# Performance work log

Measured on AMD Instinct MI355X. Metric: run time of the kernel, lower is better.

Reference implementation:

```python
"""Hybrid streaming-encoder residual block with Hymba-style parallel head groups.

Inputs:
  x : (BATCH, SEQ, D_MODEL) residual stream
  p : (DEPTH, BATCH, SEQ, 256) per-layer input embeddings
  plus all learned weights (see setup_inputs).
Output: (BATCH, SEQ, D_MODEL).

Per layer i:
  h  = rmsnorm(x)
  z  = h @ W_in  (columns partitioned: MLA q-latent | MLA kv-latent | MLA rope key | diff q | diff k | diff v)
  x += concat[MLA heads (8 x 64), differential-attention heads (4 x 128)] @ W_out
  x += W_down( silu(causal_dwconv3(h2 W_gate)) * (h2 W_up) ),  h2 = rmsnorm(x)
  x += sigmoid(rmsnorm(x) W_pg) * (p[i] W_pp)
All attention uses the block-causal chunk mask (CHUNK frames per chunk).
"""
import math
import jax
import jax.numpy as jnp
from jax import lax

D_MODEL = 1024
BATCH = 4
SEQ = 8192
DEPTH = 1

CHUNK = 64
Q_BLOCK = 128
PLE_DIM = 256
EPS = 1e-6
NEG_INF = -1e30

MLA_HEADS = 8
MLA_Q_RANK = 256
MLA_KV_RANK = 128
MLA_NOPE = 64
MLA_ROPE = 32
MLA_QK = MLA_NOPE + MLA_ROPE
MLA_V = 64
ROPE_THETA = 10000.0

DIFF_HEADS = 4
DIFF_QK = 64
DIFF_V = 2 * DIFF_QK

MIX_WIDTH = MLA_HEADS * MLA_V + DIFF_HEADS * DIFF_V

NUM_BUCKETS = 32
MAX_DISTANCE = 1024

D_FF = 2816
CONV_WIDTH = 3

OFF_Q_LAT = 0
OFF_KV_LAT = OFF_Q_LAT + MLA_Q_RANK
OFF_K_ROPE = OFF_KV_LAT + MLA_KV_RANK
OFF_DIFF_Q = OFF_K_ROPE + MLA_ROPE
OFF_DIFF_K = OFF_DIFF_Q + DIFF_HEADS * 2 * DIFF_QK
OFF_DIFF_V = OFF_DIFF_K + DIFF_HEADS * 2 * DIFF_QK
IN_COLS = OFF_DIFF_V + DIFF_HEADS * DIFF_V


def lambda_init(layer):
    return 0.8 - 0.6 * math.exp(-0.3 * layer)


def rms_norm(x, g):
    xf = x.astype(jnp.float32)
    y = xf * lax.rsqrt(jnp.mean(xf * xf, axis=-1, keepdims=True) + EPS)
    return (y * g.astype(jnp.float32)).astype(x.dtype)


def apply_rope(t, pos):
    half = t.shape[-1] // 2
    inv_freq = ROPE_THETA ** (-jnp.arange(half, dtype=jnp.float32) / half)
    ang = pos.astype(jnp.float32)[:, None] * inv_freq[None, :]
    cos = jnp.cos(ang)[None, :, None, :].astype(t.dtype)
    sin = jnp.sin(ang)[None, :, None, :].astype(t.dtype)
    t1, t2 = t[..., :half], t[..., half:]
    return jnp.concatenate([t1 * cos - t2 * sin, t2 * cos + t1 * sin], axis=-1)


def t5_bucket(rel):
    nb = NUM_BUCKETS // 2
    max_exact = nb // 2
    sign_off = (rel > 0).astype(jnp.int32) * nb
    n = jnp.abs(rel)
    nf = jnp.maximum(n, 1).astype(jnp.float32)
    large = max_exact + (jnp.log(nf / max_exact) / math.log(MAX_DISTANCE / max_exact)
                         * (nb - max_exact)).astype(jnp.int32)
    large = jnp.minimum(large, nb - 1)
    return sign_off + jnp.where(n < max_exact, n, large)


def block_indices(blk, seq):
    q_idx = blk * Q_BLOCK + jnp.arange(Q_BLOCK, dtype=jnp.int32)
    k_idx = jnp.arange(seq, dtype=jnp.int32)
    return q_idx, k_idx


def chunk_allowed(q_idx, k_idx):
    return (k_idx[None, :] // CHUNK) <= (q_idx[:, None] // CHUNK)


def to_blocks(t):
    b, s, h, d = t.shape
    return t.reshape(b, s // Q_BLOCK, Q_BLOCK, h, d).transpose(1, 0, 3, 2, 4)


def from_blocks(t):
    n, b, h, qb, d = t.shape
    return t.transpose(1, 0, 3, 2, 4).reshape(b, n * qb, h, d)


def mla_group(q_lat, kv_lat, k_rope, pos, q_lat_g, w_uq, kv_lat_g, w_ukv, q_g, k_g):
    b, s, _ = q_lat.shape
    q = (rms_norm(q_lat, q_lat_g) @ w_uq).reshape(b, s, MLA_HEADS, MLA_QK)
    kv = (rms_norm(kv_lat, kv_lat_g) @ w_ukv).reshape(b, s, MLA_HEADS, MLA_NOPE + MLA_V)
    k_nope, v = kv[..., :MLA_NOPE], kv[..., MLA_NOPE:]
    k_r = jnp.broadcast_to(k_rope[:, :, None, :], (b, s, MLA_HEADS, MLA_ROPE))
    k = jnp.concatenate([k_nope, k_r], axis=-1)
    q = rms_norm(q, q_g)
    k = rms_norm(k, k_g)
    q = jnp.concatenate([q[..., :MLA_NOPE], apply_rope(q[..., MLA_NOPE:], pos)], axis=-1)
    k = jnp.concatenate([k[..., :MLA_NOPE], apply_rope(k[..., MLA_NOPE:], pos)], axis=-1)
    k_t = k.transpose(0, 2, 1, 3)
    v_t = v.transpose(0, 2, 1, 3)
    scale = MLA_QK ** -0.5

    def one_block(args):
        qb, blk = args
        q_idx, k_idx = block_indices(blk, s)
        allowed = chunk_allowed(q_idx, k_idx)
        logits = jnp.einsum('bhqd,bhkd->bhqk', qb, k_t).astype(jnp.float32) * scale
        logits = jnp.where(allowed[None, None], logits, NEG_INF)
        probs = jax.nn.softmax(logits, axis=-1).astype(v_t.dtype)
        return jnp.einsum('bhqk,bhkd->bhqd', probs, v_t)

    o = lax.map(one_block, (to_blocks(q), jnp.arange(s // Q_BLOCK, dtype=jnp.int32)))
    return from_blocks(o).reshape(b, s, MLA_HEADS * MLA_V)


def diff_group(dq, dk, dv, q_g, k_g, lq1, lk1, lq2, lk2, out_g, rel_bias, lam_init):
    b, s, _ = dq.shape
    q = rms_norm(dq.reshape(b, s, DIFF_HEADS, 2, DIFF_QK), q_g)
    k = rms_norm(dk.reshape(b, s, DIFF_HEADS, 2, DIFF_QK), k_g)
    k_t = k.transpose(0, 2, 3, 1, 4)
    v_t = dv.reshape(b, s, DIFF_HEADS, DIFF_V).transpose(0, 2, 1, 3)
    f32 = jnp.float32
    lam = (jnp.exp(jnp.sum(lq1.astype(f32) * lk1.astype(f32)))
           - jnp.exp(jnp.sum(lq2.astype(f32) * lk2.astype(f32))) + lam_init)
    scale = DIFF_QK ** -0.5
    table = rel_bias.astype(f32)

    def one_block(args):
        qb, blk = args
        qb = qb.reshape(b, DIFF_HEADS, Q_BLOCK, 2, DIFF_QK)
        q_idx, k_idx = block_indices(blk, s)
        allowed = chunk_allowed(q_idx, k_idx)
        bias = table[t5_bucket(k_idx[None, :] - q_idx[:, None])].transpose(2, 0, 1)
        logits = jnp.einsum('bhqmd,bhmkd->bhmqk', qb, k_t).astype(f32) * scale
        logits = logits + bias[None, :, None]
        logits = jnp.where(allowed[None, None, None], logits, NEG_INF)
        probs = jax.nn.softmax(logits, axis=-1)
        attn = (probs[:, :, 0] - lam * probs[:, :, 1]).astype(v_t.dtype)
        return jnp.einsum('bhqk,bhkd->bhqd', attn, v_t)

    qf = q.reshape(b, s, DIFF_HEADS, 2 * DIFF_QK)
    o = lax.map(one_block, (to_blocks(qf), jnp.arange(s // Q_BLOCK, dtype=jnp.int32)))
    o = rms_norm(from_blocks(o), out_g) * (1.0 - lam_init)
    return o.reshape(b, s, DIFF_HEADS * DIFF_V)


def conv_ffn(h, w_gate, w_up, conv_w, conv_b, w_down):
    s = h.shape[1]
    g = h @ w_gate
    gp = jnp.pad(g, ((0, 0), (CONV_WIDTH - 1, 0), (0, 0)))
    conv = conv_b
    for j in range(CONV_WIDTH):
        conv = conv + gp[:, j:j + s, :] * conv_w[j]
    return (jax.nn.silu(conv) * (h @ w_up)) @ w_down


def setup_inputs(seed: int = 0) -> dict:
    key = jax.random.key(seed)
    ks = jax.random.split(key, 28)
    f32 = jnp.float32

    def nrm(k, shape, scale):
        return jax.random.normal(k, shape, dtype=f32) * scale

    def gain(k, shape):
        return 1.0 + 0.1 * jax.random.normal(k, shape, dtype=f32)

    return {
        'x': nrm(ks[0], (BATCH, SEQ, D_MODEL), 1.0),
        'p': nrm(ks[1], (DEPTH, BATCH, SEQ, PLE_DIM), 1.0),
        'attn_norm_g': gain(ks[2], (DEPTH, D_MODEL)),
        'w_in': nrm(ks[3], (DEPTH, D_MODEL, IN_COLS), D_MODEL ** -0.5),
        'q_lat_norm_g': gain(ks[4], (DEPTH, MLA_Q_RANK)),
        'w_uq': nrm(ks[5], (DEPTH, MLA_Q_RANK, MLA_HEADS * MLA_QK), MLA_Q_RANK ** -0.5),
        'kv_lat_norm_g': gain(ks[6], (DEPTH, MLA_KV_RANK)),
        'w_ukv': nrm(ks[7], (DEPTH, MLA_KV_RANK, MLA_HEADS * (MLA_NOPE + MLA_V)), MLA_KV_RANK ** -0.5),
        'mla_q_norm_g': gain(ks[8], (DEPTH, MLA_QK)),
        'mla_k_norm_g': gain(ks[9], (DEPTH, MLA_QK)),
        'diff_q_norm_g': gain(ks[10], (DEPTH, DIFF_QK)),
        'diff_k_norm_g': gain(ks[11], (DEPTH, DIFF_QK)),
        'lambda_q1': nrm(ks[12], (DEPTH, DIFF_QK), 0.1),
        'lambda_k1': nrm(ks[13], (DEPTH, DIFF_QK), 0.1),
        'lambda_q2': nrm(ks[14], (DEPTH, DIFF_QK), 0.1),
        'lambda_k2': nrm(ks[15], (DEPTH, DIFF_QK), 0.1),
        'diff_out_norm_g': gain(ks[16], (DEPTH, DIFF_V)),
        'rel_bias': nrm(ks[17], (NUM_BUCKETS, DIFF_HEADS), 0.5),
        'w_out': nrm(ks[18], (DEPTH, MIX_WIDTH, D_MODEL), MIX_WIDTH ** -0.5),
        'ffn_norm_g': gain(ks[19], (DEPTH, D_MODEL)),
        'w_gate': nrm(ks[20], (DEPTH, D_MODEL, D_FF), D_MODEL ** -0.5),
        'w_up': nrm(ks[21], (DEPTH, D_MODEL, D_FF), D_MODEL ** -0.5),
        'conv_w': nrm(ks[22], (DEPTH, CONV_WIDTH, D_FF), CONV_WIDTH ** -0.5),
        'conv_b': nrm(ks[23], (DEPTH, D_FF), 0.02),
        'w_down': nrm(ks[24], (DEPTH, D_FF, D_MODEL), D_FF ** -0.5),
        'ple_norm_g': gain(ks[25], (DEPTH, D_MODEL)),
        'w_ple_gate': nrm(ks[26], (DEPTH, D_MODEL, D_MODEL), D_MODEL ** -0.5),
        'w_ple_proj': nrm(ks[27], (DEPTH, PLE_DIM, D_MODEL), PLE_DIM ** -0.5),
    }


def reference(x, p, attn_norm_g, w_in, q_lat_norm_g, w_uq, kv_lat_norm_g, w_ukv,
              mla_q_norm_g, mla_k_norm_g, diff_q_norm_g, diff_k_norm_g,
              lambda_q1, lambda_k1, lambda_q2, lambda_k2, diff_out_norm_g, rel_bias,
              w_out, ffn_norm_g, w_gate, w_up, conv_w, conv_b, w_down,
              ple_norm_g, w_ple_gate, w_ple_proj):
    s = x.shape[1]
    pos = jnp.arange(s, dtype=jnp.int32)
    for i in range(DEPTH):
        h = rms_norm(x, attn_norm_g[i])
        z = h @ w_in[i]
        y_mla = mla_group(z[..., OFF_Q_LAT:OFF_KV_LAT], z[..., OFF_KV_LAT:OFF_K_ROPE],
                          z[..., OFF_K_ROPE:OFF_DIFF_Q], pos,
                          q_lat_norm_g[i], w_uq[i], kv_lat_norm_g[i], w_ukv[i],
                          mla_q_norm_g[i], mla_k_norm_g[i])
        y_diff = diff_group(z[..., OFF_DIFF_Q:OFF_DIFF_K], z[..., OFF_DIFF_K:OFF_DIFF_V],
                            z[..., OFF_DIFF_V:IN_COLS],
                            diff_q_norm_g[i], diff_k_norm_g[i],
                            lambda_q1[i], lambda_k1[i], lambda_q2[i], lambda_k2[i],
                            diff_out_norm_g[i], rel_bias, lambda_init(i))
        x = x + jnp.concatenate([y_mla, y_diff], axis=-1) @ w_out[i]
        x = x + conv_ffn(rms_norm(x, ffn_norm_g[i]), w_gate[i], w_up[i], conv_w[i], conv_b[i], w_down[i])
        gate = jax.nn.sigmoid(rms_norm(x, ple_norm_g[i]) @ w_ple_gate[i])
        x = x + gate * (p[i] @ w_ple_proj[i])
    return x
```

## Files before the change

kernel.hip:

```cpp
#include <hip/hip_runtime.h>
#include <cstdio>
#include <cstdint>
#include <cmath>

#define LAS __attribute__((address_space(3)))
#define GAS __attribute__((address_space(1)))
typedef unsigned short bf16_t;
typedef short bf16x8 __attribute__((ext_vector_type(8)));
typedef short s16x4 __attribute__((ext_vector_type(4)));
typedef short s16x8 __attribute__((ext_vector_type(8)));
typedef float f32x2 __attribute__((ext_vector_type(2)));
typedef float f32x4 __attribute__((ext_vector_type(4)));
typedef float f32x16 __attribute__((ext_vector_type(16)));
typedef unsigned u32x2 __attribute__((ext_vector_type(2)));
typedef unsigned u32x4 __attribute__((ext_vector_type(4)));
typedef __bf16 bf16x2_t __attribute__((ext_vector_type(2)));

constexpr int D_MODEL = 1024, BATCH = 4, SEQ = 8192, PLE_DIM = 256, T_TOK = BATCH * SEQ;
constexpr int D_FF = 2816;
constexpr int OFF_Q_LAT = 0, OFF_KV_LAT = 256, OFF_K_ROPE = 384, OFF_DIFF_Q = 416, OFF_DIFF_K = 928, OFF_DIFF_V = 1440, IN_COLS = 1952;
constexpr float EPS = 1e-6f;
constexpr float LOG2E = 1.4426950408889634f;
constexpr int ZLD = 1024;
constexpr int Z_DQ = 512;
__host__ __device__ __forceinline__ size_t kimg(int nch, int bh, int t, int c, int r) { return ((((size_t)bh * (SEQ / 64) + t) * nch + c) * 64 + r) * 8; }
__host__ __device__ __forceinline__ size_t vimg(int nd, int bh, int t, int d0, int ks, int r16, int col) { return ((((size_t)bh * (SEQ / 64) + t) * nd + d0) * 4 + ks) * 512 + r16 * 32 + col; }

__device__ __forceinline__ unsigned cvtpk(float lo, float hi) { f32x2 v = {lo, hi}; bf16x2_t b = __builtin_convertvector(v, bf16x2_t); return __builtin_bit_cast(unsigned, b); }
__device__ __forceinline__ float bf2f(short h) { return __uint_as_float(((unsigned)(unsigned short)h) << 16); }
__device__ __forceinline__ float bflo(unsigned w) { return __uint_as_float(w << 16); }
__device__ __forceinline__ float bfhi(unsigned w) { return __uint_as_float(w & 0xffff0000u); }

namespace pg8 {
constexpr int BM = 256, BK = 64, HALF = 128, HTB = HALF * BK * 2, STAGE_BYTES = 8 * HTB, NXCD = 8, WGM = 8;
__host__ __device__ __forceinline__ int lds_byte(int r, int c) { const int st = (r >> 4) * 2 + (c >> 5), rr = r & 15, cc = c & 31, ob = rr * 64 + cc * 2; return st * 1024 + (ob ^ (((ob >> 9) & 1) << 5)); }
__host__ __device__ __forceinline__ void stage_rc(int b, int& R, int& C) { const int st = b / 1024, sb = b % 1024, swz = sb ^ (((sb >> 9) & 1) << 5); R = (st >> 1) * 16 + swz / 64; C = (st & 1) * 32 + (swz % 64) / 2; }
__host__ __device__ __forceinline__ int perm32(int rho) { const int n = rho >> 4, i = rho & 15; return 8 * (i >> 2) + 4 * n + (i & 3); }

struct Unit { int pm, pn; };
struct Gemm { const bf16_t* A; const bf16_t* Bt; int M, N, K, lda; };

struct StaticOrder {
    int nM, nN, nwg, G, c;
    __host__ __device__ void init(int M, int N, int G_, int c_) { nM = M / BM; nN = N / BM; nwg = nM * nN; G = G_; c = c_; }
    __host__ __device__ bool next(int i, Unit& u) const {
        const long L = (long)i * G + c; if (L >= nwg) return false;
        int wgid = (int)L; { const int q = nwg / NXCD, r = nwg % NXCD, xcd = wgid % NXCD, off = wgid / NXCD; wgid = (xcd < r ? xcd * (q + 1) : r * (q + 1) + (xcd - r) * q) + off; }
        const int nig = WGM * nN, gid = wgid / nig, fm = gid * WGM, gsz = (nM - fm) < WGM ? (nM - fm) : WGM;
        u.pm = fm + ((wgid % nig) % gsz); u.pn = (wgid % nig) / gsz; return true;
    }
};

template <class Epi, class Sched>
__device__ __forceinline__ void gemm_phase(LAS unsigned char* lds, const Gemm g, const Sched& S, const Epi& E) {
    const int tid = threadIdx.x, wid = __builtin_amdgcn_readfirstlane(tid >> 6), lane = tid & 63, wr = wid >> 2, wc = wid & 3, fr = lane & 15, fq = lane >> 4;
    const int K = g.K, nt = K / BK, lda = g.lda;
    unsigned voffA[2], voffB[2];
#pragma unroll
    for (int i = 0; i < 2; ++i) { int R, C; stage_rc(tid * 16 + i * 8192, R, C); const int Rb = (R & ~31) + perm32(R & 31);
        voffA[i] = (unsigned)(R * lda + C) * 2u; voffB[i] = (unsigned)(Rb * K + C) * 2u; }
    const size_t kstep = (size_t)(BK * 2);
    const size_t hstepA = (size_t)HALF * lda * 2, hstepB = (size_t)HALF * K * 2;
    const size_t tstepA = 2 * hstepA, tstepB = 2 * hstepB;
    const unsigned ldsw = (unsigned)wid * 1024u;
    const int aoff = lds_byte(wr * 64 + fr, fq * 8), boff = lds_byte(wc * 32 + fr, fq * 8);
#define PG8_SA(b, h) (((b) * 2 + (h)) * HTB)
#define PG8_SB(b, h) ((4 + (b) * 2 + (h)) * HTB)
#define PG8_STAGE(bufoff, gbase, voff) do { _Pragma("unroll") for (int _i = 0; _i < 2; ++_i) \
        __builtin_amdgcn_global_load_lds((const unsigned*)((const char*)(gbase) + (voff)[_i]), (LAS unsigned*)(lds + (bufoff) + ldsw + _i * 8192), 16, 0, 0); } while (0)
#define PG8_LDA(dst, b, h) do { _Pragma("unroll") for (int m = 0; m < 4; ++m) _Pragma("unroll") for (int k = 0; k < 2; ++k) dst[m][k] = *(const LAS bf16x8*)(lds + PG8_SA(b, h) + aoff + m * 2048 + k * 1024); } while (0)
#define PG8_LDB(dst, b, h) do { _Pragma("unroll") for (int n = 0; n < 2; ++n) _Pragma("unroll") for (int k = 0; k < 2; ++k) dst[n][k] = *(const LAS bf16x8*)(lds + PG8_SB(b, h) + boff + n * 2048 + k * 1024); } while (0)
#define PG8_MMA(ai, bj, At, Bt) do { __builtin_amdgcn_s_setprio(1); _Pragma("unroll") for (int m = 0; m < 4; ++m) _Pragma("unroll") for (int n = 0; n < 2; ++n) _Pragma("unroll") for (int k = 0; k < 2; ++k) \
        acc[ai][bj][m][n] = __builtin_amdgcn_mfma_f32_16x16x32_bf16(Bt[n][k], At[m][k], acc[ai][bj][m][n], 0, 0, 0); __builtin_amdgcn_s_setprio(0); } while (0)
#define PG8_WAIT_V(n) asm volatile("s_waitcnt vmcnt(" #n ")" ::: "memory")
#define PG8_WAIT_L(n) asm volatile("s_waitcnt lgkmcnt(" #n ")" ::: "memory")
#define PG8_BAR __builtin_amdgcn_s_barrier()
#define PG8_SCHED __builtin_amdgcn_sched_barrier(0)
    Unit cur, nxt; int ui = 0;
    if (!S.next(0, cur)) return;
    f32x4 acc[2][2][4][2];
#pragma unroll
    for (int a = 0; a < 2; ++a)
#pragma unroll
        for (int b = 0; b < 2; ++b)
#pragma unroll
            for (int m = 0; m < 4; ++m)
#pragma unroll
                for (int n = 0; n < 2; ++n) acc[a][b][m][n] = (f32x4){0.f, 0.f, 0.f, 0.f};
    bf16x8 At[4][2], B0[2][2], B1[2][2];
    const char* cA = (const char*)g.A + (size_t)cur.pm * tstepA; const char* cB = (const char*)g.Bt + (size_t)cur.pn * tstepB;
    PG8_STAGE(PG8_SB(0, 0), cB, voffB); PG8_STAGE(PG8_SB(0, 1), cB + hstepB, voffB); PG8_STAGE(PG8_SA(0, 0), cA, voffA); PG8_STAGE(PG8_SA(0, 1), cA + hstepA, voffA);
    if (wr == 1) PG8_BAR;
    PG8_WAIT_V(2); PG8_BAR;
    PG8_STAGE(PG8_SB(1, 0), cB + kstep, voffB); PG8_STAGE(PG8_SA(1, 0), cA + kstep, voffA); PG8_STAGE(PG8_SB(1, 1), cB + hstepB + kstep, voffB);
    PG8_WAIT_V(6); PG8_BAR;
    for (;;) {
        const bool has_next = S.next(ui + 1, nxt);
        const char* nA = has_next ? (const char*)g.A + (size_t)nxt.pm * tstepA : cA; const char* nB = has_next ? (const char*)g.Bt + (size_t)nxt.pn * tstepB : cB;
#pragma unroll 1
        for (int t = 0; t < nt; t += 2) {
            const bool last = (t == nt - 2);
            const char* a1 = cA + (size_t)(t + 1) * kstep;
            const char* a2 = last ? nA : cA + (size_t)(t + 2) * kstep; const char* b2 = last ? nB : cB + (size_t)(t + 2) * kstep;
            const char* a3 = a2 + kstep; const char* b3 = b2 + kstep;
            PG8_LDB(B0, 0, 0); PG8_LDB(B1, 0, 1); PG8_SCHED; PG8_LDA(At, 0, 0); PG8_STAGE(PG8_SA(1, 1), a1 + hstepA, voffA);
            PG8_WAIT_V(8); PG8_WAIT_L(0); PG8_BAR; PG8_MMA(0, 0, At, B0); PG8_MMA(0, 1, At, B1); PG8_BAR; PG8_SCHED;
            PG8_LDA(At, 0, 1); PG8_STAGE(PG8_SB(0, 0), b2, voffB); PG8_STAGE(PG8_SB(0, 1), b2 + hstepB, voffB); PG8_STAGE(PG8_SA(0, 0), a2, voffA);
            PG8_WAIT_V(8); PG8_WAIT_L(0); PG8_BAR; PG8_MMA(1, 0, At, B0); PG8_MMA(1, 1, At, B1); PG8_BAR; PG8_SCHED;
            PG8_LDB(B0, 1, 0); PG8_LDB(B1, 1, 1); PG8_SCHED; PG8_LDA(At, 1, 0); PG8_STAGE(PG8_SA(0, 1), a2 + hstepA, voffA);
            PG8_WAIT_V(8); PG8_WAIT_L(0); PG8_BAR; PG8_MMA(0, 0, At, B0); PG8_MMA(0, 1, At, B1); PG8_BAR; PG8_SCHED;
            PG8_LDA(At, 1, 1); PG8_STAGE(PG8_SB(1, 0), b3, voffB); PG8_STAGE(PG8_SB(1, 1), b3 + hstepB, voffB); PG8_STAGE(PG8_SA(1, 0), a3, voffA);
            PG8_WAIT_V(8); PG8_WAIT_L(0); PG8_BAR; PG8_MMA(1, 0, At, B0); PG8_MMA(1, 1, At, B1); PG8_BAR; PG8_SCHED;
        }
        if (wr == 0) PG8_BAR;
        E(acc, cur, wr, wc, fr, fq);
        if (!has_next) break;
#pragma unroll
        for (int a = 0; a < 2; ++a)
#pragma unroll
            for (int b = 0; b < 2; ++b)
#pragma unroll
                for (int m = 0; m < 4; ++m)
#pragma unroll
                    for (int n = 0; n < 2; ++n) acc[a][b][m][n] = (f32x4){0.f, 0.f, 0.f, 0.f};
        cur = nxt; cA = nA; cB = nB; ++ui;
        if (wr == 1) PG8_BAR;
    }
    PG8_WAIT_V(0);
    PG8_BAR;
#undef PG8_SA
#undef PG8_SB
#undef PG8_STAGE
#undef PG8_LDA
#undef PG8_LDB
#undef PG8_MMA
#undef PG8_WAIT_V
#undef PG8_WAIT_L
#undef PG8_BAR
#undef PG8_SCHED
}
}

constexpr int NWAVES_C = 8;
typedef f32x4 AccT[2][2][4][2];
__device__ __forceinline__ u32x4 pack8(const f32x4 a, const f32x4 b) { u32x4 w; w.x = cvtpk(a[0], a[1]); w.y = cvtpk(a[2], a[3]); w.z = cvtpk(b[0], b[1]); w.w = cvtpk(b[2], b[3]); return w; }
__device__ __forceinline__ float sq4(const f32x4 a) { return (a[0] * a[0] + a[1] * a[1]) + (a[2] * a[2] + a[3] * a[3]); }
__device__ __forceinline__ float red_fq(float s) { s += __shfl_xor(s, 16); s += __shfl_xor(s, 32); return s; }

__device__ __forceinline__ void v_piece_store(LAS unsigned char* scr, int fr, int fq, const u32x4 w, bf16_t* piece) {
    *(LAS u32x4*)(scr + fr * 64 + fq * 16) = w;
    asm volatile("" ::: "memory");
    LAS unsigned char* tp = scr + (fq & 1) * 32 + (fr & 3) * 8 + (4 * (fq >> 1) + (fr >> 2)) * 64;
    const s16x4 lo = __builtin_bit_cast(s16x4, __builtin_amdgcn_ds_read_tr16_b64_v4i16((LAS s16x4*)tp)), hh = __builtin_bit_cast(s16x4, __builtin_amdgcn_ds_read_tr16_b64_v4i16((LAS s16x4*)(tp + 512)));
    asm volatile("" ::: "memory");
    *(s16x8*)(piece + (fq * 16 + fr) * 8) = (s16x8){lo[0], lo[1], lo[2], lo[3], hh[0], hh[1], hh[2], hh[3]};
}

struct EpiIn {
    LAS unsigned char* vscr; bf16_t* Z; bf16_t* DKI; bf16_t* DVI; float* SSQ; float* SSKV; float* KRR; float* KRSS; const float* rope; const float* gdq; const float* gdk; const float* gmk;
    __device__ __forceinline__ void operator()(const AccT& acc, const pg8::Unit& u, int wr, int wc, int fr, int fq) const {
        const int pn = u.pn, row0 = u.pm * 256 + wr * 64 + fr;
        if (pn >= 6) {
#pragma unroll
            for (int ai = 0; ai < 2; ++ai)
#pragma unroll
                for (int m = 0; m < 4; ++m) { const int row = row0 + ai * 128 + m * 16, b = row >> 13, sq = row & (SEQ - 1);
#pragma unroll
                    for (int bj = 0; bj < 2; ++bj)
                        v_piece_store(vscr + (wr * 4 + wc) * 1024, fr, fq, pack8(acc[ai][bj][m][0], acc[ai][bj][m][1]), DVI + vimg(4, b * 4 + 2 * (pn - 6) + bj, sq >> 6, wc, m, 0, 0)); }
        } else if (pn == 0) {
#pragma unroll
            for (int ai = 0; ai < 2; ++ai)
#pragma unroll
                for (int m = 0; m < 4; ++m) { const int row = row0 + ai * 128 + m * 16; bf16_t* rp = Z + (size_t)row * ZLD + pn * 256 + wc * 32 + 8 * fq; float s = 0.f;
#pragma unroll
                    for (int bj = 0; bj < 2; ++bj) { *(u32x4*)(rp + bj * 128) = pack8(acc[ai][bj][m][0], acc[ai][bj][m][1]); s += sq4(acc[ai][bj][m][0]) + sq4(acc[ai][bj][m][1]); }
                    if (pn == 0) { s = red_fq(s); if (fq == 0) SSQ[(size_t)row * 4 + wc] = s; } }
        } else if (pn == 1) {
#pragma unroll
            for (int ai = 0; ai < 2; ++ai)
#pragma unroll
                for (int m = 0; m < 4; ++m) { const int row = row0 + ai * 128 + m * 16;
                    *(u32x4*)(Z + (size_t)row * ZLD + 256 + wc * 32 + 8 * fq) = pack8(acc[ai][0][m][0], acc[ai][0][m][1]);
                    float s = red_fq(sq4(acc[ai][0][m][0]) + sq4(acc[ai][0][m][1])); if (fq == 0) SSKV[(size_t)row * 4 + wc] = s;
                    if (wc == 0) {
                        const f32x4 v0 = acc[ai][1][m][0], v1 = acc[ai][1][m][1];
                        float ss = red_fq(sq4(v0) + sq4(v1)); if (fq == 0) KRSS[row] = ss;
                        const f32x4 g0 = *(const f32x4*)(gmk + 64 + 8 * fq), g1 = *(const f32x4*)(gmk + 64 + 8 * fq + 4);
                        const f32x4 a0 = v0 * g0, a1 = v1 * g1;
                        f32x4 b0, b1;
#pragma unroll
                        for (int e = 0; e < 4; ++e) { b0[e] = __shfl_xor(a0[e], 32); b1[e] = __shfl_xor(a1[e], 32); }
                        const int pos = row & (SEQ - 1); const float* rp = rope + (size_t)pos * 32 + 8 * (fq & 1);
                        const f32x4 c0 = *(const f32x4*)(rp), c1 = *(const f32x4*)(rp + 4), s0 = *(const f32x4*)(rp + 16), s1 = *(const f32x4*)(rp + 20);
                        f32x4 o0, o1;
                        if (fq < 2) { o0 = a0 * c0 - b0 * s0; o1 = a1 * c1 - b1 * s1; } else { o0 = a0 * c0 + b0 * s0; o1 = a1 * c1 + b1 * s1; }
                        *(f32x4*)(KRR + (size_t)row * 32 + 8 * fq) = o0; *(f32x4*)(KRR + (size_t)row * 32 + 8 * fq + 4) = o1;
                    } }
        } else {
            const bool isq = pn < 4; const float* g = isq ? gdq : gdk; const float sc = isq ? 0.125f * LOG2E : 1.0f;
            const int G = 4 * ((pn - 2) & 1) + wc; const int colb = Z_DQ + 64 * G + 8 * fq;
            f32x4 gg[2][2];
#pragma unroll
            for (int bj = 0; bj < 2; ++bj) { gg[bj][0] = *(const f32x4*)(g + 32 * bj + 8 * fq) * sc; gg[bj][1] = *(const f32x4*)(g + 32 * bj + 8 * fq + 4) * sc; }
#pragma unroll
            for (int ai = 0; ai < 2; ++ai)
#pragma unroll
                for (int m = 0; m < 4; ++m) { const int row = row0 + ai * 128 + m * 16;
                    float s = (sq4(acc[ai][0][m][0]) + sq4(acc[ai][0][m][1])) + (sq4(acc[ai][1][m][0]) + sq4(acc[ai][1][m][1])); s = red_fq(s);
                    const float r = rsqrtf(s * (1.0f / 64.0f) + EPS);
#pragma unroll
                    for (int bj = 0; bj < 2; ++bj) { const u32x4 w = pack8(acc[ai][bj][m][0] * gg[bj][0] * r, acc[ai][bj][m][1] * gg[bj][1] * r);
                        if (isq) *(u32x4*)(Z + (size_t)row * ZLD + colb + 32 * bj) = w;
                        else *(u32x4*)(DKI + kimg(8, (row >> 13) * 8 + G, (row & (SEQ - 1)) >> 6, 4 * bj + fq, row & 63)) = w; } }
        }
    }
};

template <bool KV> struct EpiUp {
    LAS unsigned char* vscr; bf16_t* QR; bf16_t* KM; bf16_t* VM; const float* SSQ; const float* SSKV; const float* KRR; const float* KRSS; const float* gmk;
    __device__ __forceinline__ void operator()(const AccT& acc, const pg8::Unit& u, int wr, int wc, int fr, int fq) const {
        const int pn = u.pn, row0 = u.pm * 256 + wr * 64 + fr;
        if (!KV || pn >= 2) {
            const float* SSp = KV ? SSKV : SSQ; const float inv = KV ? (1.0f / 128.0f) : (1.0f / 256.0f);
#pragma unroll
            for (int ai = 0; ai < 2; ++ai)
#pragma unroll
                for (int m = 0; m < 4; ++m) { const int row = row0 + ai * 128 + m * 16;
                    const f32x4 s4 = *(const f32x4*)(SSp + (size_t)row * 4); const float r = rsqrtf(((s4[0] + s4[1]) + (s4[2] + s4[3])) * inv + EPS);
#pragma unroll
                    for (int bj = 0; bj < 2; ++bj) { const u32x4 w = pack8(acc[ai][bj][m][0] * r, acc[ai][bj][m][1] * r);
                        if (!KV) *(u32x4*)(QR + (size_t)row * 768 + pn * 256 + bj * 128 + wc * 32 + 8 * fq) = w;
                        else { const int sq = row & (SEQ - 1);
                            v_piece_store(vscr + (wr * 4 + wc) * 1024, fr, fq, w, VM + vimg(2, (row >> 13) * 8 + 4 * (pn - 2) + 2 * bj + (wc >> 1), sq >> 6, wc & 1, m, 0, 0)); } }
                    if (m & 1) asm volatile("" ::: "memory"); }
        } else {
            const int hh = 4 * pn + wc;
            f32x4 gg[2][2];
#pragma unroll
            for (int bj = 0; bj < 2; ++bj) { gg[bj][0] = *(const f32x4*)(gmk + 32 * bj + 8 * fq); gg[bj][1] = *(const f32x4*)(gmk + 32 * bj + 8 * fq + 4); }
#pragma unroll
            for (int ai = 0; ai < 2; ++ai)
#pragma unroll
                for (int m = 0; m < 4; ++m) { const int row = row0 + ai * 128 + m * 16;
                    const f32x4 s4 = *(const f32x4*)(SSKV + (size_t)row * 4); const float r = rsqrtf(((s4[0] + s4[1]) + (s4[2] + s4[3])) * (1.0f / 128.0f) + EPS);
                    float s = (sq4(acc[ai][0][m][0]) + sq4(acc[ai][0][m][1])) + (sq4(acc[ai][1][m][0]) + sq4(acc[ai][1][m][1]));
                    s = red_fq(s) * (r * r);
                    const float rk = rsqrtf((s + KRSS[row]) * (1.0f / 96.0f) + EPS), rr = r * rk;
                    const int bhk = (row >> 13) * 8 + hh, tk = (row & (SEQ - 1)) >> 6, rwk = row & 63;
#pragma unroll
                    for (int bj = 0; bj < 2; ++bj) *(u32x4*)(KM + kimg(12, bhk, tk, 4 * bj + fq, rwk)) = pack8(acc[ai][bj][m][0] * gg[bj][0] * rr, acc[ai][bj][m][1] * gg[bj][1] * rr);
                    const f32x4 k0 = *(const f32x4*)(KRR + (size_t)row * 32 + 8 * fq), k1 = *(const f32x4*)(KRR + (size_t)row * 32 + 8 * fq + 4);
                    *(u32x4*)(KM + kimg(12, bhk, tk, 8 + fq, rwk)) = pack8(k0 * rk, k1 * rk);
                    asm volatile("" ::: "memory"); }
        }
    }
};

template <bool XI_BF16> struct EpiRes {
    const void* xi; bf16_t* XB; float* SS;
    __device__ __forceinline__ void operator()(const AccT& acc, const pg8::Unit& u, int wr, int wc, int fr, int fq) const {
        const int row0 = u.pm * 256 + wr * 64 + fr, col0 = u.pn * 256 + wc * 32 + 8 * fq;
#pragma unroll
        for (int ai = 0; ai < 2; ++ai) {
            u32x4 rb[4][2]; f32x4 rf[4][2][2];
#pragma unroll
            for (int m = 0; m < 4; ++m) { const size_t off = (size_t)(row0 + ai * 128 + m * 16) * D_MODEL + col0;
#pragma unroll
                for (int bj = 0; bj < 2; ++bj) {
                    if constexpr (XI_BF16) rb[m][bj] = *(const u32x4*)((const bf16_t*)xi + off + bj * 128);
                    else { rf[m][bj][0] = *(const f32x4*)((const float*)xi + off + bj * 128); rf[m][bj][1] = *(const f32x4*)((const float*)xi + off + bj * 128 + 4); } } }
#pragma unroll
            for (int m = 0; m < 4; ++m) { const int row = row0 + ai * 128 + m * 16; const size_t off = (size_t)row * D_MODEL + col0; float s = 0.f;
#pragma unroll
                for (int bj = 0; bj < 2; ++bj) { f32x4 a, b;
                    if constexpr (XI_BF16) { const u32x4 w = rb[m][bj]; a = (f32x4){bflo(w.x), bfhi(w.x), bflo(w.y), bfhi(w.y)}; b = (f32x4){bflo(w.z), bfhi(w.z), bflo(w.w), bfhi(w.w)}; }
                    else { a = rf[m][bj][0]; b = rf[m][bj][1]; }
                    a += acc[ai][bj][m][0]; b += acc[ai][bj][m][1];
                    *(u32x4*)(XB + off + bj * 128) = pack8(a, b); s += sq4(a) + sq4(b); }
                s = red_fq(s); if (fq == 0) SS[(size_t)row * 16 + u.pn * 4 + wc] = s; }
            asm volatile("" ::: "memory"); }
    }
};
__device__ __forceinline__ float rstd_from16(const float* SS, int row, int fq) {
    const f32x4 s4 = *(const f32x4*)(SS + (size_t)row * 16 + 4 * fq); const float s = red_fq((s4[0] + s4[1]) + (s4[2] + s4[3]));
    return rsqrtf(s * (1.0f / 1024.0f) + EPS);
}
struct EpiGate {
    bf16_t* Gt; const float* SS;
    __device__ __forceinline__ void operator()(const AccT& acc, const pg8::Unit& u, int wr, int wc, int fr, int fq) const {
        const int row0 = u.pm * 256 + wr * 64 + fr, col0 = u.pn * 256 + wc * 32 + 8 * fq;
#pragma unroll
        for (int ai = 0; ai < 2; ++ai)
#pragma unroll
            for (int m = 0; m < 4; ++m) { const int row = row0 + ai * 128 + m * 16; const float r = rstd_from16(SS, row, fq);
#pragma unroll
                for (int bj = 0; bj < 2; ++bj) *(u32x4*)(Gt + (size_t)row * D_FF + col0 + bj * 128) = pack8(acc[ai][bj][m][0] * r, acc[ai][bj][m][1] * r); }
    }
};
template <int CTRL> __device__ __forceinline__ unsigned dpp_ror(unsigned v) { return (unsigned)__builtin_amdgcn_update_dpp(0, (int)v, CTRL, 0xf, 0xf, false); }
struct EpiUpAct {
    const bf16_t* Gt; bf16_t* ACT; const float* SS; const float* cw; const float* cb;
    __device__ __forceinline__ void operator()(const AccT& acc, const pg8::Unit& u, int wr, int wc, int fr, int fq) const {
#pragma unroll
        for (int bj = 0; bj < 2; ++bj) { const int col = u.pn * 256 + bj * 128 + wc * 32 + 8 * fq;
            float w0[8], w1[8], w2[8], bb[8];
#pragma unroll
            for (int h = 0; h < 2; ++h) { const f32x4 a = *(const f32x4*)(cw + col + 4 * h), b = *(const f32x4*)(cw + D_FF + col + 4 * h), c = *(const f32x4*)(cw + 2 * D_FF + col + 4 * h), d = *(const f32x4*)(cb + col + 4 * h);
#pragma unroll
                for (int e = 0; e < 4; ++e) { w0[4 * h + e] = a[e]; w1[4 * h + e] = b[e]; w2[4 * h + e] = c[e]; bb[4 * h + e] = d[e]; } }
#pragma unroll
            for (int ai = 0; ai < 2; ++ai) { const int strip0 = u.pm * 256 + ai * 128 + wr * 64;
                const bool seq0 = (strip0 & (SEQ - 1)) == 0;
                u32x4 g[5];
                g[0] = (u32x4){0u, 0u, 0u, 0u};
                if (!seq0) g[0] = *(const u32x4*)(Gt + (size_t)(strip0 - 16 + fr) * D_FF + col);
#pragma unroll
                for (int m = 0; m < 4; ++m) g[m + 1] = *(const u32x4*)(Gt + (size_t)(strip0 + 16 * m + fr) * D_FF + col);
#pragma unroll
                for (int m = 0; m < 4; ++m) { const int row = strip0 + 16 * m + fr; const float r = rstd_from16(SS, row, fq);
                    float uu[8]; { const f32x4 a = acc[ai][bj][m][0] * r, b = acc[ai][bj][m][1] * r;
#pragma unroll
                        for (int e = 0; e < 4; ++e) { uu[e] = a[e]; uu[4 + e] = b[e]; } }
                    float o[8];
#pragma unroll
                    for (int w = 0; w < 4; ++w) { const unsigned x2 = g[m + 1][w];
                        const unsigned x1 = (unsigned)__builtin_amdgcn_update_dpp((int)dpp_ror<0x121>(g[m][w]), (int)g[m + 1][w], 0x111, 0xf, 0xf, false);
                        const unsigned x0 = (unsigned)__builtin_amdgcn_update_dpp((int)dpp_ror<0x122>(g[m][w]), (int)g[m + 1][w], 0x112, 0xf, 0xf, false);
#pragma unroll
                        for (int hh = 0; hh < 2; ++hh) { const int e = 2 * w + hh; const float a0 = hh ? bfhi(x0) : bflo(x0), a1 = hh ? bfhi(x1) : bflo(x1), a2 = hh ? bfhi(x2) : bflo(x2);
                            const float c = bb[e] + w0[e] * a0 + w1[e] * a1 + w2[e] * a2;
                            o[e] = c * __builtin_amdgcn_rcpf(1.0f + __builtin_amdgcn_exp2f(-c * LOG2E)) * uu[e]; } }
                    u32x4 wv; wv.x = cvtpk(o[0], o[1]); wv.y = cvtpk(o[2], o[3]); wv.z = cvtpk(o[4], o[5]); wv.w = cvtpk(o[6], o[7]);
                    *(u32x4*)(ACT + (size_t)row * D_FF + col) = wv; } } }
    }
};
struct EpiBf {
    bf16_t* O;
    __device__ __forceinline__ void operator()(const AccT& acc, const pg8::Unit& u, int wr, int wc, int fr, int fq) const {
        const int row0 = u.pm * 256 + wr * 64 + fr, col0 = u.pn * 256 + wc * 32 + 8 * fq;
#pragma unroll
        for (int ai = 0; ai < 2; ++ai)
#pragma unroll
            for (int m = 0; m < 4; ++m) { const size_t off = (size_t)(row0 + ai * 128 + m * 16) * D_MODEL + col0;
#pragma unroll
                for (int bj = 0; bj < 2; ++bj) *(u32x4*)(O + off + bj * 128) = pack8(acc[ai][bj][m][0], acc[ai][bj][m][1]); }
    }
};
struct EpiPle {
    float* xo; const bf16_t* X2; const bf16_t* PR; const float* SS;
    __device__ __forceinline__ void operator()(const AccT& acc, const pg8::Unit& u, int wr, int wc, int fr, int fq) const {
        const int row0 = u.pm * 256 + wr * 64 + fr, col0 = u.pn * 256 + wc * 32 + 8 * fq;
#pragma unroll
        for (int ai = 0; ai < 2; ++ai) {
            u32x4 xw[4][2], pq[4][2]; float rr[4];
#pragma unroll
            for (int m = 0; m < 4; ++m) { const int row = row0 + ai * 128 + m * 16; const size_t off = (size_t)row * D_MODEL + col0; rr[m] = rstd_from16(SS, row, fq);
#pragma unroll
                for (int bj = 0; bj < 2; ++bj) { xw[m][bj] = *(const u32x4*)(X2 + off + bj * 128); pq[m][bj] = *(const u32x4*)(PR + off + bj * 128); } }
#pragma unroll
            for (int m = 0; m < 4; ++m) { const size_t off = (size_t)(row0 + ai * 128 + m * 16) * D_MODEL + col0; const float r = rr[m];
#pragma unroll
                for (int bj = 0; bj < 2; ++bj) { const size_t o2 = off + bj * 128;
#pragma unroll
                    for (int n = 0; n < 2; ++n) { const unsigned x0 = n ? xw[m][bj].z : xw[m][bj].x, x1 = n ? xw[m][bj].w : xw[m][bj].y, q0 = n ? pq[m][bj].z : pq[m][bj].x, q1 = n ? pq[m][bj].w : pq[m][bj].y;
                        const f32x4 x2 = (f32x4){bflo(x0), bfhi(x0), bflo(x1), bfhi(x1)}, pr = (f32x4){bflo(q0), bfhi(q0), bflo(q1), bfhi(q1)}; const f32x4 gt = acc[ai][bj][m][n] * r; f32x4 o;
#pragma unroll
                        for (int e = 0; e < 4; ++e) o[e] = x2[e] + pr[e] * __builtin_amdgcn_rcpf(1.0f + __builtin_amdgcn_exp2f(-gt[e] * LOG2E));
                        *(f32x4*)(xo + o2 + 4 * n) = o; } } }
            asm volatile("" ::: "memory"); }
    }
};

struct IdleOrder {
    int base, ic, nidle, count, ncol;
    __device__ bool next(int i, pg8::Unit& u) const { const int v = ic + nidle * i; if (ic < 0 || v >= count) return false; const int w = base + v; u.pm = w / ncol; u.pn = w % ncol; return true; }
};
struct PanelOrder {
    int base, ic, per, count;
    __device__ bool next(int i, pg8::Unit& u) const { const int v = per * ic + i; if (i >= per || v >= count) return false; const int w = base + v; u.pm = w >> 2; u.pn = w & 3; return true; }
};
__device__ __forceinline__ void convert_p_rows(const float* p_in, bf16_t* PB, int row0, int nrows, int tid) {
    const size_t e0 = (size_t)row0 * PLE_DIM / 8, n8 = (size_t)nrows * PLE_DIM / 8;
    for (size_t i = tid; i < n8; i += 4 * NWAVES_C * 64) { f32x4 a[4], b[4];
#pragma unroll
        for (int q = 0; q < 4; ++q) { const size_t ii = i + (size_t)q * NWAVES_C * 64; if (ii < n8) { a[q] = *(const GAS f32x4*)(p_in + (e0 + ii) * 8); b[q] = *(const GAS f32x4*)(p_in + (e0 + ii) * 8 + 4); } }
#pragma unroll
        for (int q = 0; q < 4; ++q) { const size_t ii = i + (size_t)q * NWAVES_C * 64; if (ii < n8) *(GAS u32x4*)(PB + (e0 + ii) * 8) = pack8(a[q], b[q]); } }
    asm volatile("s_waitcnt vmcnt(0)" ::: "memory"); __syncthreads();
}

namespace attn {
__device__ __forceinline__ int crow(int r, int hi) { return (r & 3) + 8 * (r >> 2) + 4 * hi; }
__device__ __forceinline__ void glds16(const void* gbase, unsigned voff, unsigned lds_dst) { unsigned keep;
    asm volatile("s_mov_b32 %0, m0\n\ts_mov_b32 m0, %2\n\ts_nop 0\n\tglobal_load_lds_dwordx4 %1, %3\n\ts_mov_b32 m0, %0" : "=&s"(keep) : "v"(voff), "s"(lds_dst), "s"(gbase) : "memory"); }
typedef LAS const char* lds_cptr;
__device__ __forceinline__ s16x4 vtr(lds_cptr p) { return __builtin_bit_cast(s16x4, __builtin_amdgcn_ds_read_tr16_b64_v4i16((LAS s16x4*)p)); }
#define AT_WAITBAR(N) asm volatile("s_waitcnt vmcnt(" #N ") lgkmcnt(0)\n\ts_barrier" ::: "memory")
#define AT_BAR() asm volatile("s_waitcnt lgkmcnt(0)\n\ts_barrier" ::: "memory")
#define AT_WAITBAR_NL(N) asm volatile("s_waitcnt vmcnt(" #N ")\n\ts_barrier" ::: "memory")

template <int NKS, int ND, int NKSL = 3> struct Cfg {
    static constexpr int KSLOT = NKS * 2048, VSLOT = ND * 4096, NCH = NKS * 2;
    static constexpr int LDS_K = 0, LDS_V = NKSL * KSLOT, LDS_WS = LDS_V + 3 * VSLOT, LDS_OST = LDS_WS + 2048, OSTW = ND * 2048, LDS_BIAS = LDS_OST + 8 * OSTW, LDS_END = LDS_BIAS + 4096;
    static constexpr int NKD = (NCH > 8) ? 2 : 1, NVD = (ND * 4) / 8, NDMA = NKD + NVD;
};
struct UnitP { const bf16_t* Q; int ldq; const bf16_t* K; int ldk; const bf16_t* V; int ldv; bf16_t* O; int ldo; int qb; long rowbase; const float* btab; const float* bound; const bf16_t* O1; bf16_t* Yc; const float* gout; const float* lamp; };

constexpr float THR = 8.0f;


template <int NKS, int ND, bool PV, bool QK> struct Ops {
    static constexpr int QCH = NKS / ND, B = (PV ? 4 : 0) + (QK ? 2 * QCH : 0), N = ND * B;
    static_assert(NKS % ND == 0, "k-steps split evenly over the d-blocks");
    __host__ __device__ static constexpr int kind(int i) { return (PV && (i % B) < 4) ? 0 : 1; }
    __host__ __device__ static constexpr int a(int i) { const int blk = i / B, j = i % B; return (PV && j < 4) ? blk : blk * QCH + (j - (PV ? 4 : 0)) / 2; }
    __host__ __device__ static constexpr int b(int i) { const int j = i % B; return (PV && j < 4) ? j : (j - (PV ? 4 : 0)) % 2; }
};
template <int NKS, int ND, bool PV, bool QK>
__device__ __forceinline__ void mfma_slot(f32x16 (&o)[ND], f32x16& p0, f32x16& p1, const u32x4 (&pw)[4], const bf16x8 (&qr)[NKS], const f32x16& negm, lds_cptr kp, lds_cptr vp) {
    typedef Ops<NKS, ND, PV, QK> OP;
    constexpr int AT_D = (ND >= 4) ? 6 : 8;
    s16x4 flo[AT_D], fhi[AT_D];
#define AT_LOAD(i) do { if (OP::kind(i) == 0) { const bf16x8 vv_ = *(const LAS bf16x8*)(vp + OP::a(i) * 4096 + OP::b(i) * 1024); flo[(i) % AT_D] = (s16x4){vv_[0], vv_[1], vv_[2], vv_[3]}; fhi[(i) % AT_D] = (s16x4){vv_[4], vv_[5], vv_[6], vv_[7]}; } \
        else { const bf16x8 kk_ = *(const LAS bf16x8*)(kp + OP::a(i) * 2048 + OP::b(i) * 512); flo[(i) % AT_D] = (s16x4){kk_[0], kk_[1], kk_[2], kk_[3]}; fhi[(i) % AT_D] = (s16x4){kk_[4], kk_[5], kk_[6], kk_[7]}; } } while (0)
#pragma unroll
    for (int i = 0; i < AT_D && i < OP::N; ++i) AT_LOAD(i);
    __builtin_amdgcn_sched_barrier(0);
#pragma unroll
    for (int i = 0; i < OP::N; ++i) {
        const s16x4 lo = flo[i % AT_D], hh = fhi[i % AT_D];
        const bf16x8 f = (bf16x8){lo[0], lo[1], lo[2], lo[3], hh[0], hh[1], hh[2], hh[3]};
        if (OP::kind(i) == 0) o[OP::a(i)] = __builtin_amdgcn_mfma_f32_32x32x16_bf16(__builtin_bit_cast(bf16x8, pw[OP::b(i)]), f, o[OP::a(i)], 0, 0, 0);
        else if (OP::b(i) == 0) p0 = (OP::a(i) == 0) ? __builtin_amdgcn_mfma_f32_32x32x16_bf16(f, qr[0], negm, 0, 0, 0) : __builtin_amdgcn_mfma_f32_32x32x16_bf16(f, qr[OP::a(i)], p0, 0, 0, 0);
        else p1 = (OP::a(i) == 0) ? __builtin_amdgcn_mfma_f32_32x32x16_bf16(f, qr[0], negm, 0, 0, 0) : __builtin_amdgcn_mfma_f32_32x32x16_bf16(f, qr[OP::a(i)], p1, 0, 0, 0);
        if (i + AT_D < OP::N) AT_LOAD(i + AT_D);
        __builtin_amdgcn_sched_barrier(0);
    }

#undef AT_LOAD
}

template <int NKS, int ND, bool MLA>
__device__ __forceinline__ void attn_unit(const UnitP& P, LAS unsigned char* lds, const float* __restrict__ rope, const float* __restrict__ gq) {
    typedef Cfg<NKS, ND> C;
    int tid = threadIdx.x; asm volatile("" : "+v"(tid));
    const int lane = tid & 63, r32 = lane & 31, hi = lane >> 5; const int wid = __builtin_amdgcn_readfirstlane(tid >> 6);
    const int grp = wid >> 2, q0 = P.qb * 256, NT = 4 * P.qb + 4, tmax = 4 * P.qb + (wid >> 1);
    bf16x8 qr[NKS];
    { const bf16_t* Qw = P.Q + (size_t)(P.rowbase + q0 + wid * 32 + r32) * P.ldq + hi * 8;
      if constexpr (MLA) {
        float qf[NKS][8]; float ss = 0.f;
#pragma unroll
        for (int d0 = 0; d0 < NKS; ++d0) { const bf16x8 raw = *(const bf16x8*)(Qw + d0 * 16);
#pragma unroll
            for (int j = 0; j < 8; ++j) { qf[d0][j] = bf2f(raw[j]); ss += qf[d0][j] * qf[d0][j]; } }
        ss += __shfl_xor(ss, 32);
        const float r = rsqrtf(ss * (1.0f / 96.0f) + EPS);
#pragma unroll
        for (int d0 = 0; d0 < NKS; ++d0) { const f32x4 g0 = *(const f32x4*)(gq + 16 * d0 + 8 * hi), g1 = *(const f32x4*)(gq + 16 * d0 + 8 * hi + 4);
#pragma unroll
            for (int j = 0; j < 4; ++j) { qf[d0][j] *= r * g0[j]; qf[d0][4 + j] *= r * g1[j]; } }
        const int pos = q0 + wid * 32 + r32; const float* rp = rope + (size_t)pos * 32 + 8 * hi;
        const f32x4 c0 = *(const f32x4*)rp, c1 = *(const f32x4*)(rp + 4), s0 = *(const f32x4*)(rp + 16), s1 = *(const f32x4*)(rp + 20);
#pragma unroll
        for (int j = 0; j < 8; ++j) { const float c = j < 4 ? c0[j & 3] : c1[j & 3], s = j < 4 ? s0[j & 3] : s1[j & 3]; const float a = qf[4][j], b = qf[5][j]; qf[4][j] = a * c - b * s; qf[5][j] = b * c + a * s; }
        const float sc = 0.10206207261596577f * LOG2E;
#pragma unroll
        for (int d0 = 0; d0 < NKS; ++d0) { u32x4 w; w.x = cvtpk(qf[d0][0] * sc, qf[d0][1] * sc); w.y = cvtpk(qf[d0][2] * sc, qf[d0][3] * sc); w.z = cvtpk(qf[d0][4] * sc, qf[d0][5] * sc); w.w = cvtpk(qf[d0][6] * sc, qf[d0][7] * sc);
            qr[d0] = __builtin_bit_cast(bf16x8, w); }
      } else {
#pragma unroll
        for (int d0 = 0; d0 < NKS; ++d0) qr[d0] = *(const bf16x8*)(Qw + d0 * 16);
      } }
    LAS float* wsf = (LAS float*)(lds + C::LDS_WS) + wid * 64;
    const bool fixed_ref = __builtin_amdgcn_readfirstlane(__float_as_int(*P.bound)) < __float_as_int(64.0f) && *P.bound >= 0.f;
    if constexpr (!MLA) { LAS float* tb = (LAS float*)(lds + C::LDS_BIAS); tb[tid] = P.btab[tid]; tb[tid + 512] = P.btab[tid + 512]; }
    asm volatile("s_waitcnt vmcnt(0)" ::: "memory");
    const unsigned lds0 = (unsigned)(size_t)lds;
    const bf16_t* kbase = P.K; const bf16_t* vbase = P.V;
    const unsigned koff0 = (unsigned)(wid * 1024 + lane * 16), koff1 = (unsigned)((8 + (wid & 3)) * 1024 + lane * 16);
    const unsigned kdst0 = lds0 + C::LDS_K + wid * 1024, kdst1 = lds0 + C::LDS_K + (8 + (wid & 3)) * 1024;
    const unsigned voff0 = (unsigned)(wid * 1024 + lane * 16), voff1 = voff0 + 8192u;
    const unsigned vdst0 = lds0 + C::LDS_V + wid * 1024, vdst1 = vdst0 + 8192;
    const size_t ktile = (size_t)C::KSLOT / 2, vtile = (size_t)C::VSLOT / 2;
#define DMA_K(t, slotoff) do { const bf16_t* kb_ = kbase + (size_t)(t) * ktile; glds16(kb_, koff0, (unsigned)__builtin_amdgcn_readfirstlane(kdst0 + (slotoff))); \
        if constexpr (C::NKD == 2) { if (grp == 0) glds16(kb_, koff1, (unsigned)__builtin_amdgcn_readfirstlane(kdst1 + (slotoff))); } } while (0)
#define DMA_V(t, slotoff) do { const bf16_t* vb_ = vbase + (size_t)(t) * vtile; glds16(vb_, voff0, (unsigned)__builtin_amdgcn_readfirstlane(vdst0 + (slotoff))); \
        if constexpr (C::NVD == 2) glds16(vb_, voff1, (unsigned)__builtin_amdgcn_readfirstlane(vdst1 + (slotoff))); } while (0)
    const lds_cptr kp0 = (lds_cptr)lds + C::LDS_K + hi * 1024 + r32 * 16;
    const lds_cptr vp0 = (lds_cptr)lds + C::LDS_V + lane * 16;
    DMA_K(0, 0); DMA_K(1, C::KSLOT); DMA_V(0, 0);
    static_assert(C::NDMA == 3, "three LDS-DMA pieces per wave per tile");
    if (C::NKD == 2 && grp == 1) { AT_WAITBAR(2); } else { AT_WAITBAR(3); }
    float mhat = 0.f, l_reg = 0.f; f32x16 o[ND]; f32x16 negm = f32x16{}; f32x16 p0 = f32x16{}, p1 = f32x16{}; u32x4 pw[4];
#pragma unroll
    for (int d = 0; d < ND; ++d) o[d] = f32x16{};
#pragma unroll
    for (int k = 0; k < 4; ++k) pw[k] = (u32x4){0u, 0u, 0u, 0u};
#if defined(PROBE_MFMA2)
    f32x16 od_[ND], dp0_ = f32x16{}, dp1_ = f32x16{};
#pragma unroll
    for (int d = 0; d < ND; ++d) od_[d] = f32x16{};
#endif
    int ks0 = 0, ks1 = C::KSLOT, ks2 = 2 * C::KSLOT;
    int vsm = 2 * C::VSLOT, vs0 = 0, vs1 = C::VSLOT;
    if (grp == 1) AT_BAR();
    for (int t = 0; t <= NT; ++t) {
        const bool gk = t + 2 < NT, gv = t + 1 < NT;
        { const bool do_pv = (t >= 1 && t - 1 <= tmax), do_qk = (t < NT && t <= tmax);
          const lds_cptr vp = vp0 + vsm, kp = kp0 + ks0;
          if (do_pv && do_qk) mfma_slot<NKS, ND, true, true>(o, p0, p1, pw, qr, negm, kp, vp);
          else if (do_qk) mfma_slot<NKS, ND, false, true>(o, p0, p1, pw, qr, negm, kp, vp);
          else if (do_pv) mfma_slot<NKS, ND, true, false>(o, p0, p1, pw, qr, negm, kp, vp); }
#if defined(PROBE_MFMA2)
        if constexpr (MLA) { const bool do_pv = (t >= 1 && t - 1 <= tmax), do_qk = (t < NT && t <= tmax); const lds_cptr vp = vp0 + vsm, kp = kp0 + ks0;
          if (do_pv && do_qk) { mfma_slot<NKS, ND, true, true>(od_, dp0_, dp1_, pw, qr, negm, kp, vp); asm volatile("" :: "v"(od_[0]), "v"(od_[1]), "v"(dp0_), "v"(dp1_)); } }
#endif
        if (t == NT) break;
        const int cnt = (gk ? C::NKD : 0) + (gv ? C::NVD : 0);
#define AT_CLOSE() do { if (cnt == 3) { AT_WAITBAR(3); } else if (cnt == 2) { AT_WAITBAR(2); } else if (cnt == 1) { AT_WAITBAR(1); } else { AT_WAITBAR(0); } } while (0)
        if (grp == 1) { AT_WAITBAR(0); } else AT_BAR();
        if (gk) DMA_K(t + 2, ks2);
        if (gv) DMA_V(t + 1, vs1);
        if (t <= tmax) {
            if constexpr (!MLA) {
                const int dmin = q0 + wid * 32 - 64 * t - 63;
                if (dmin < 559) { const LAS float* tb = (const LAS float*)(lds + C::LDS_BIAS) + (dmin + r32 + 63 + 63 - 4 * hi);
#pragma unroll
                    for (int r = 0; r < 16; ++r) { const int kk = (r & 3) + 8 * (r >> 2); p0[r] += tb[-kk]; p1[r] += tb[-kk - 32]; } }
            }
            if (!fixed_ref) {
            float a = fmaxf(fmaxf(p0[0], p0[1]), p1[0]), b = fmaxf(fmaxf(p0[2], p0[3]), p1[1]); a = fmaxf(fmaxf(a, p1[2]), p1[3]);
#pragma unroll
            for (int r = 4; r < 16; r += 4) { a = fmaxf(fmaxf(a, p0[r]), p0[r + 1]); b = fmaxf(fmaxf(b, p0[r + 2]), p0[r + 3]); a = fmaxf(fmaxf(a, p1[r]), p1[r + 1]); b = fmaxf(fmaxf(b, p1[r + 2]), p1[r + 3]); }
            float rm = fmaxf(a, b); { auto rr = __builtin_amdgcn_permlane32_swap(__float_as_uint(rm), __float_as_uint(rm), false, false); rm = fmaxf(__uint_as_float(rr[0]), __uint_as_float(rr[1])); }
            if (t == 0 || __any(rm > THR)) {
                const float dl = (t == 0) ? rm : fmaxf(rm, 0.f); mhat += dl;
#pragma unroll
                for (int r = 0; r < 16; ++r) { p0[r] -= dl; p1[r] -= dl; }
#pragma unroll
                for (int r = 0; r < 16; ++r) negm[r] = -mhat;
                if (t != 0) { const float f = __builtin_amdgcn_exp2f(-dl); l_reg *= f; if (hi == 0) wsf[r32] = f;
                    asm volatile("s_waitcnt lgkmcnt(0)" ::: "memory");
#pragma unroll
                    for (int r = 0; r < 16; ++r) { const float fr_ = wsf[crow(r, hi)];
#pragma unroll
                        for (int d = 0; d < ND; ++d) o[d][r] *= fr_; } }
            }
            }
            float sacc = 0.f;
#pragma unroll
            for (int r = 0; r < 16; ++r) { p0[r] = __builtin_amdgcn_exp2f(p0[r]); p1[r] = __builtin_amdgcn_exp2f(p1[r]); sacc += p0[r] + p1[r]; }
            l_reg += sacc;
#if defined(PROBE_SM2)
            if constexpr (MLA) { float dsum_ = 0.f;
#pragma unroll
                for (int r = 0; r < 16; ++r) { dsum_ += __builtin_amdgcn_exp2f(p0[r] - 1.0f) + __builtin_amdgcn_exp2f(p1[r] - 1.0f); }
                asm volatile("" :: "v"(dsum_)); }
#endif
            pw[0] = (u32x4){cvtpk(p0[0], p0[1]), cvtpk(p0[2], p0[3]), cvtpk(p0[4], p0[5]), cvtpk(p0[6], p0[7])};
            pw[1] = (u32x4){cvtpk(p0[8], p0[9]), cvtpk(p0[10], p0[11]), cvtpk(p0[12], p0[13]), cvtpk(p0[14], p0[15])};
            pw[2] = (u32x4){cvtpk(p1[0], p1[1]), cvtpk(p1[2], p1[3]), cvtpk(p1[4], p1[5]), cvtpk(p1[6], p1[7])};
            pw[3] = (u32x4){cvtpk(p1[8], p1[9]), cvtpk(p1[10], p1[11]), cvtpk(p1[12], p1[13]), cvtpk(p1[14], p1[15])};
        }
        if (grp == 0) AT_CLOSE(); else AT_BAR();
        { const int k_ = ks0; ks0 = ks1; ks1 = ks2; ks2 = k_; const int v_ = vsm; vsm = vs0; vs0 = vs1; vs1 = v_; }
    }
    if (grp == 0) AT_BAR();
    { auto rr = __builtin_amdgcn_permlane32_swap(__float_as_uint(l_reg), __float_as_uint(l_reg), false, false); l_reg = __uint_as_float(rr[0]) + __uint_as_float(rr[1]); }
    if (hi == 0) wsf[32 + r32] = l_reg;
    asm volatile("s_waitcnt lgkmcnt(0)" ::: "memory");
    { int le = lane; asm volatile("" : "+v"(le));
      const int r32e = le & 31, hie = le >> 5;
      LAS bf16_t* stg = (LAS bf16_t*)(lds + C::LDS_OST + wid * C::OSTW);
      constexpr int RW = ND * 32;
#pragma unroll
      for (int r = 0; r < 16; ++r) { const int orow = (r & 3) + 8 * (r >> 2); const float rl = __builtin_amdgcn_rcpf(wsf[32 + 4 * hie + orow]);
#pragma unroll
          for (int d0 = 0; d0 < ND; ++d0) { const unsigned w = cvtpk(o[d0][r] * rl, 0.f); stg[(4 * hie + r32e) + orow * RW + d0 * 32 + (RW - 1) * 4 * hie] = (bf16_t)(w & 0xffffu); } }
      asm volatile("s_waitcnt lgkmcnt(0)" ::: "memory");
      constexpr int CPR = ND * 4, RPI = 64 / CPR;
      const int rowl = le / CPR, ch = le % CPR;
      const LAS bf16_t* sp = stg + rowl * RW + ch * 8;
      bf16_t* Ow = P.O + (size_t)(P.rowbase + q0 + wid * 32 + rowl) * P.ldo + ch * 8;
      if (MLA || P.O1 == nullptr) {
#pragma unroll
          for (int i = 0; i < ND * 2; ++i) { const u32x4 v = *(const LAS u32x4*)(sp + i * RPI * RW); *(u32x4*)(Ow + (size_t)(i * RPI) * P.ldo) = v; }
      } else {
          const float lam = *P.lamp; const f32x4 g0 = *(const f32x4*)(P.gout + ch * 8) * 0.8f, g1 = *(const f32x4*)(P.gout + ch * 8 + 4) * 0.8f;
          const bf16_t* O1p = P.O1 + (size_t)(P.rowbase + q0 + wid * 32 + rowl) * 1024 + ch * 8; bf16_t* Yp = P.Yc + (size_t)(P.rowbase + q0 + wid * 32 + rowl) * 1024 + ch * 8;
#pragma unroll
          for (int i = 0; i < ND * 2; ++i) { const u32x4 v2 = *(const LAS u32x4*)(sp + i * RPI * RW); const u32x4 v1 = *(const u32x4*)(O1p + (size_t)(i * RPI) * 1024);
              f32x4 a = (f32x4){bflo(v1.x) - lam * bflo(v2.x), bfhi(v1.x) - lam * bfhi(v2.x), bflo(v1.y) - lam * bflo(v2.y), bfhi(v1.y) - lam * bfhi(v2.y)};
              f32x4 b = (f32x4){bflo(v1.z) - lam * bflo(v2.z), bfhi(v1.z) - lam * bfhi(v2.z), bflo(v1.w) - lam * bflo(v2.w), bfhi(v1.w) - lam * bfhi(v2.w)};
              float ss = sq4(a) + sq4(b); ss += __shfl_xor(ss, 1); ss += __shfl_xor(ss, 2); ss += __shfl_xor(ss, 4); ss += __shfl_xor(ss, 8);
              const float r = rsqrtf(ss * (1.0f / 128.0f) + EPS);
              *(u32x4*)(Yp + (size_t)(i * RPI) * 1024) = pack8(a * g0 * r, b * g1 * r); }
      } }
    AT_BAR();
#undef DMA_K
#undef DMA_V
#undef AT_CLOSE
}

template <int NKS, int ND, bool MLA>
__device__ __forceinline__ void attn_unit_iw(const UnitP& P, LAS unsigned char* lds, const float* __restrict__ rope, const float* __restrict__ gq) {
    typedef Cfg<NKS, ND, 4> C;
    int tid = threadIdx.x; asm volatile("" : "+v"(tid));
    const int lane = tid & 63, r32 = lane & 31, hi = lane >> 5; const int wid = __builtin_amdgcn_readfirstlane(tid >> 6);
    const int grp = wid >> 2, q0 = P.qb * 256, NT = 4 * P.qb + 4, tmax = 4 * P.qb + (wid >> 1);
    bf16x8 qr[NKS];
    { const bf16_t* Qw = P.Q + (size_t)(P.rowbase + q0 + wid * 32 + r32) * P.ldq + hi * 8;
      if constexpr (MLA) {
        float qf[NKS][8]; float ss = 0.f;
#pragma unroll
        for (int d0 = 0; d0 < NKS; ++d0) { const bf16x8 raw = *(const bf16x8*)(Qw + d0 * 16);
#pragma unroll
            for (int j = 0; j < 8; ++j) { qf[d0][j] = bf2f(raw[j]); ss += qf[d0][j] * qf[d0][j]; } }
        ss += __shfl_xor(ss, 32);
        const float r = rsqrtf(ss * (1.0f / 96.0f) + EPS);
#pragma unroll
        for (int d0 = 0; d0 < NKS; ++d0) { const f32x4 g0 = *(const f32x4*)(gq + 16 * d0 + 8 * hi), g1 = *(const f32x4*)(gq + 16 * d0 + 8 * hi + 4);
#pragma unroll
            for (int j = 0; j < 4; ++j) { qf[d0][j] *= r * g0[j]; qf[d0][4 + j] *= r * g1[j]; } }
        const int pos = q0 + wid * 32 + r32; const float* rp = rope + (size_t)pos * 32 + 8 * hi;
        const f32x4 c0 = *(const f32x4*)rp, c1 = *(const f32x4*)(rp + 4), s0 = *(const f32x4*)(rp + 16), s1 = *(const f32x4*)(rp + 20);
#pragma unroll
        for (int j = 0; j < 8; ++j) { const float c = j < 4 ? c0[j & 3] : c1[j & 3], s = j < 4 ? s0[j & 3] : s1[j & 3]; const float a = qf[4][j], b = qf[5][j]; qf[4][j] = a * c - b * s; qf[5][j] = b * c + a * s; }
        const float sc = 0.10206207261596577f * LOG2E;
#pragma unroll
        for (int d0 = 0; d0 < NKS; ++d0) { u32x4 w; w.x = cvtpk(qf[d0][0] * sc, qf[d0][1] * sc); w.y = cvtpk(qf[d0][2] * sc, qf[d0][3] * sc); w.z = cvtpk(qf[d0][4] * sc, qf[d0][5] * sc); w.w = cvtpk(qf[d0][6] * sc, qf[d0][7] * sc);
            qr[d0] = __builtin_bit_cast(bf16x8, w); }
      } else {
#pragma unroll
        for (int d0 = 0; d0 < NKS; ++d0) qr[d0] = *(const bf16x8*)(Qw + d0 * 16);
      } }
    LAS float* wsf = (LAS float*)(lds + C::LDS_WS) + wid * 64;
    const bool fixed_ref = __builtin_amdgcn_readfirstlane(__float_as_int(*P.bound)) < __float_as_int(64.0f) && *P.bound >= 0.f;
    if constexpr (!MLA) { LAS float* tb = (LAS float*)(lds + C::LDS_BIAS); tb[tid] = P.btab[tid]; tb[tid + 512] = P.btab[tid + 512]; }
    asm volatile("s_waitcnt vmcnt(0)" ::: "memory");
    const unsigned lds0 = (unsigned)(size_t)lds;
    const bf16_t* kbase = P.K; const bf16_t* vbase = P.V;
    const unsigned koff0 = (unsigned)(wid * 1024 + lane * 16), koff1 = (unsigned)((8 + (wid & 3)) * 1024 + lane * 16);
    const unsigned kdst0 = lds0 + C::LDS_K + wid * 1024, kdst1 = lds0 + C::LDS_K + (8 + (wid & 3)) * 1024;
    const unsigned voff0 = (unsigned)(wid * 1024 + lane * 16), voff1 = voff0 + 8192u;
    const unsigned vdst0 = lds0 + C::LDS_V + wid * 1024, vdst1 = vdst0 + 8192;
    const size_t ktile = (size_t)C::KSLOT / 2, vtile = (size_t)C::VSLOT / 2;
#define DMA_K(t, slotoff) do { const bf16_t* kb_ = kbase + (size_t)(t) * ktile; glds16(kb_, koff0, (unsigned)__builtin_amdgcn_readfirstlane(kdst0 + (slotoff))); \
        if constexpr (C::NKD == 2) glds16(kb_, koff1, (unsigned)__builtin_amdgcn_readfirstlane(kdst1 + (slotoff))); } while (0)
#define DMA_V(t, slotoff) do { const bf16_t* vb_ = vbase + (size_t)(t) * vtile; glds16(vb_, voff0, (unsigned)__builtin_amdgcn_readfirstlane(vdst0 + (slotoff))); \
        if constexpr (C::NVD == 2) glds16(vb_, voff1, (unsigned)__builtin_amdgcn_readfirstlane(vdst1 + (slotoff))); } while (0)
    const lds_cptr kp0 = (lds_cptr)lds + C::LDS_K + hi * 1024 + r32 * 16;
    const lds_cptr vp0 = (lds_cptr)lds + C::LDS_V + lane * 16;
    DMA_K(0, 0); DMA_K(1, C::KSLOT); DMA_K(2, 2 * C::KSLOT); DMA_V(0, 0);
    static_assert(C::NDMA == 3, "three LDS-DMA pieces per wave per tile");
    AT_WAITBAR(3);
    float l_reg = 0.f; f32x16 o[ND]; f32x16 pA0, pA1, pB0, pB1; u32x4 pw[4];
#pragma unroll
    for (int d = 0; d < ND; ++d) o[d] = f32x16{};
#pragma unroll
    for (int k = 0; k < 4; ++k) pw[k] = (u32x4){0u, 0u, 0u, 0u};
    int ks0 = 0, ks1 = C::KSLOT, ks2 = 2 * C::KSLOT, ks3 = 3 * C::KSLOT;
    s16x4 flo[(ND >= 4) ? 6 : 8], fhi[(ND >= 4) ? 6 : 8];
    int vsm = 2 * C::VSLOT, vs0 = 0, vs1 = C::VSLOT;
    (void)grp; (void)fixed_ref; (void)wsf;
    constexpr int NQK = 2 * NKS, NPV = 4 * ND, NOPS = NQK + NPV, WD = 6;
    constexpr int FA = (32 + NQK - 1) / NQK, FP = (16 + NQK - 1) / NQK, FE = 32 / NPV;
    static_assert(32 % NPV == 0, "exps split evenly over the P.V gaps");
#define PE(P0_, P1_, e_) (((e_) < 16) ? P0_[(e_) & 15] : P1_[(e_) & 15])
#define W_LOAD(i_) do { if ((i_) < NQK) { const bf16x8 kk_ = *(const LAS bf16x8*)(kp_ + ((i_) / 2) * 2048 + ((i_) % 2) * 512); flo[(i_) % WD] = (s16x4){kk_[0], kk_[1], kk_[2], kk_[3]}; fhi[(i_) % WD] = (s16x4){kk_[4], kk_[5], kk_[6], kk_[7]}; } \
        else { const bf16x8 vv_ = *(const LAS bf16x8*)(vp_ + (((i_) - NQK) / 4) * 4096 + (((i_) - NQK) % 4) * 1024); flo[(i_) % WD] = (s16x4){vv_[0], vv_[1], vv_[2], vv_[3]}; fhi[(i_) % WD] = (s16x4){vv_[4], vv_[5], vv_[6], vv_[7]}; } } while (0)
#define W_FRAG(i_) ((bf16x8){flo[(i_) % WD][0], flo[(i_) % WD][1], flo[(i_) % WD][2], flo[(i_) % WD][3], fhi[(i_) % WD][0], fhi[(i_) % WD][1], fhi[(i_) % WD][2], fhi[(i_) % WD][3]})
#define ISSUE_DMA(t_) do { if ((t_) + 3 < NT) DMA_K((t_) + 3, ks3); if ((t_) + 1 < NT) DMA_V((t_) + 1, vs1); } while (0)
#define PREFILL(t_) do { if ((t_) + 1 <= tmax) { const lds_cptr kn_ = kp0 + ks1; _Pragma("unroll") for (int i = 0; i < WD; ++i) { const bf16x8 kk_ = *(const LAS bf16x8*)(kn_ + (i / 2) * 2048 + (i % 2) * 512); flo[i] = (s16x4){kk_[0], kk_[1], kk_[2], kk_[3]}; fhi[i] = (s16x4){kk_[4], kk_[5], kk_[6], kk_[7]}; } } } while (0)
#define BIAS(C0_, C1_, t_) do { if constexpr (!MLA) { const int dmin_ = q0 + wid * 32 - 64 * (t_) - 63; \
        if (dmin_ < 559) { const LAS float* tb_ = (const LAS float*)(lds + C::LDS_BIAS) + (dmin_ + r32 + 126 - 4 * hi); \
            _Pragma("unroll") for (int r = 0; r < 16; ++r) { const int kk_ = (r & 3) + 8 * (r >> 2); C0_[r] += tb_[-kk_]; C1_[r] += tb_[-kk_ - 32]; } } } } while (0)
#define SUMPACK_ALL(P0_, P1_) do { float sa_ = 0.f; _Pragma("unroll") for (int e = 0; e < 32; ++e) sa_ += PE(P0_, P1_, e); l_reg += sa_; \
        _Pragma("unroll") for (int w = 0; w < 16; ++w) pw[w / 4][w % 4] = cvtpk(PE(P0_, P1_, 2 * w), PE(P0_, P1_, 2 * w + 1)); } while (0)
#define STEP(C0_, C1_, P0_, P1_, t_) do { \
        const lds_cptr kp_ = kp0 + ks0, vp_ = vp0 + vsm; \
        __builtin_amdgcn_sched_barrier(0); \
        float sacc_ = 0.f; \
        _Pragma("unroll") for (int g = 0; g < NQK; ++g) { const bf16x8 f_ = W_FRAG(g); \
            if ((g & 1) == 0) C0_ = (g / 2 == 0) ? __builtin_amdgcn_mfma_f32_32x32x16_bf16(f_, qr[0], (f32x16){}, 0, 0, 0) : __builtin_amdgcn_mfma_f32_32x32x16_bf16(f_, qr[g / 2], C0_, 0, 0, 0); \
            else C1_ = (g / 2 == 0) ? __builtin_amdgcn_mfma_f32_32x32x16_bf16(f_, qr[0], (f32x16){}, 0, 0, 0) : __builtin_amdgcn_mfma_f32_32x32x16_bf16(f_, qr[g / 2], C1_, 0, 0, 0); \
            if (g + WD < NOPS) W_LOAD(g + WD); \
            _Pragma("unroll") for (int j = 0; j < FA; ++j) { if (g * FA + j < 32) sacc_ += PE(P0_, P1_, (g * FA + j) & 31); } \
            _Pragma("unroll") for (int j = 0; j < FP; ++j) { if (g * FP + j < 16) { unsigned pk_ = cvtpk(PE(P0_, P1_, (2 * (g * FP + j)) & 31), PE(P0_, P1_, (2 * (g * FP + j) + 1) & 31)); asm volatile("" : "+v"(pk_)); pw[((g * FP + j) & 15) / 4][(g * FP + j) % 4] = pk_; } } \
            asm volatile("" : "+v"(sacc_)); \
            if (g == 1) { if ((t_) + 3 < NT) DMA_K((t_) + 3, ks3); } \
            if (g == 5) { if ((t_) + 1 < NT) DMA_V((t_) + 1, vs1); } \
            __builtin_amdgcn_sched_barrier(0); } \
        l_reg += sacc_; \
        BIAS(C0_, C1_, t_); \
        __builtin_amdgcn_sched_barrier(0); \
        _Pragma("unroll") for (int h = 0; h < NPV; ++h) { const bf16x8 f_ = W_FRAG(NQK + h); \
            o[h / 4] = __builtin_amdgcn_mfma_f32_32x32x16_bf16(__builtin_bit_cast(bf16x8, pw[h % 4]), f_, o[h / 4], 0, 0, 0); \
            if (NQK + h + WD < NOPS) W_LOAD(NQK + h + WD); \
            _Pragma("unroll") for (int j = 0; j < FE; ++j) { if (h * FE + j < 16) C0_[(h * FE + j) & 15] = __builtin_amdgcn_exp2f(C0_[(h * FE + j) & 15]); else C1_[(h * FE + j) & 15] = __builtin_amdgcn_exp2f(C1_[(h * FE + j) & 15]); } \
            if (h * FE < 16) asm volatile("" : "+v"(C0_)); else asm volatile("" : "+v"(C1_)); \
            __builtin_amdgcn_sched_barrier(0); } \
        PREFILL(t_); \
    } while (0)
#define DRAIN(P0_, P1_) do { SUMPACK_ALL(P0_, P1_); f32x16 d0_ = f32x16{}, d1_ = f32x16{}; const f32x16 z_ = f32x16{}; mfma_slot<NKS, ND, true, false>(o, d0_, d1_, pw, qr, z_, kp0 + ks0, vp0 + vsm); } while (0)
#define AT_CLOSE(t_) do { const int cnt_ = (((t_) + 3 < NT) ? C::NKD : 0) + (((t_) + 1 < NT) ? C::NVD : 0); \
        if (cnt_ == 3) { AT_WAITBAR_NL(3); } else if (cnt_ == 2) { AT_WAITBAR_NL(2); } else if (cnt_ == 1) { AT_WAITBAR_NL(1); } else { AT_WAITBAR_NL(0); } } while (0)
#define ROTATE() do { const int k_ = ks0; ks0 = ks1; ks1 = ks2; ks2 = ks3; ks3 = k_; const int v_ = vsm; vsm = vs0; vs0 = vs1; vs1 = v_; } while (0)
#define SLOT(C0_, C1_, P0_, P1_, t_) do { if ((t_) <= tmax) { STEP(C0_, C1_, P0_, P1_, t_); } else { ISSUE_DMA(t_); if ((t_) == tmax + 1) { DRAIN(P0_, P1_); } } AT_CLOSE(t_); ROTATE(); } while (0)
    { ISSUE_DMA(0);
      const f32x16 z_ = f32x16{};
      mfma_slot<NKS, ND, false, true>(o, pA0, pA1, pw, qr, z_, kp0 + ks0, vp0 + vsm);
      BIAS(pA0, pA1, 0);
#pragma unroll
      for (int r = 0; r < 16; ++r) { pA0[r] = __builtin_amdgcn_exp2f(pA0[r]); pA1[r] = __builtin_amdgcn_exp2f(pA1[r]); }
      PREFILL(0);
      AT_CLOSE(0); ROTATE(); }
    int t = 1; const int tlast = tmax < NT - 1 ? tmax : NT - 1;
#pragma unroll 1
    for (; t + 1 <= tlast; t += 2) {
        STEP(pB0, pB1, pA0, pA1, t); AT_CLOSE(t); ROTATE();
        STEP(pA0, pA1, pB0, pB1, t + 1); AT_CLOSE(t + 1); ROTATE();
    }
    if (t <= tlast) { STEP(pB0, pB1, pA0, pA1, t); AT_CLOSE(t); ROTATE(); pA0 = pB0; pA1 = pB1; ++t; }
    if (t < NT) { ISSUE_DMA(t); DRAIN(pA0, pA1); AT_CLOSE(t); ROTATE(); ++t; }
#pragma unroll 1
    for (; t < NT; ++t) { ISSUE_DMA(t); AT_CLOSE(t); ROTATE(); }
    if (tmax == NT - 1) { DRAIN(pA0, pA1); }
#undef PE
#undef W_LOAD
#undef W_FRAG
#undef ISSUE_DMA
#undef PREFILL
#undef BIAS
#undef SUMPACK_ALL
#undef STEP
#undef DRAIN
#undef ROTATE
#undef SLOT
    { auto rr = __builtin_amdgcn_permlane32_swap(__float_as_uint(l_reg), __float_as_uint(l_reg), false, false); l_reg = __uint_as_float(rr[0]) + __uint_as_float(rr[1]); }
    if (hi == 0) wsf[32 + r32] = l_reg;
    asm volatile("s_waitcnt lgkmcnt(0)" ::: "memory");
    { int le = lane; asm volatile("" : "+v"(le));
      const int r32e = le & 31, hie = le >> 5;
      LAS bf16_t* stg = (LAS bf16_t*)(lds + C::LDS_OST + wid * C::OSTW);
      constexpr int RW = ND * 32;
#pragma unroll
      for (int r = 0; r < 16; ++r) { const int orow = (r & 3) + 8 * (r >> 2); const float rl = __builtin_amdgcn_rcpf(wsf[32 + 4 * hie + orow]);
#pragma unroll
          for (int d0 = 0; d0 < ND; ++d0) { const unsigned w = cvtpk(o[d0][r] * rl, 0.f); stg[(4 * hie + r32e) + orow * RW + d0 * 32 + (RW - 1) * 4 * hie] = (bf16_t)(w & 0xffffu); } }
      asm volatile("s_waitcnt lgkmcnt(0)" ::: "memory");
      constexpr int CPR = ND * 4, RPI = 64 / CPR;
      const int rowl = le / CPR, ch = le % CPR;
      const LAS bf16_t* sp = stg + rowl * RW + ch * 8;
      bf16_t* Ow = P.O + (size_t)(P.rowbase + q0 + wid * 32 + rowl) * P.ldo + ch * 8;
      if (MLA || P.O1 == nullptr) {
#pragma unroll
          for (int i = 0; i < ND * 2; ++i) { const u32x4 v = *(const LAS u32x4*)(sp + i * RPI * RW); *(u32x4*)(Ow + (size_t)(i * RPI) * P.ldo) = v; }
      } else {
          const float lam = *P.lamp; const f32x4 g0 = *(const f32x4*)(P.gout + ch * 8) * 0.8f, g1 = *(const f32x4*)(P.gout + ch * 8 + 4) * 0.8f;
          const bf16_t* O1p = P.O1 + (size_t)(P.rowbase + q0 + wid * 32 + rowl) * 1024 + ch * 8; bf16_t* Yp = P.Yc + (size_t)(P.rowbase + q0 + wid * 32 + rowl) * 1024 + ch * 8;
#pragma unroll
          for (int i = 0; i < ND * 2; ++i) { const u32x4 v2 = *(const LAS u32x4*)(sp + i * RPI * RW); const u32x4 v1 = *(const u32x4*)(O1p + (size_t)(i * RPI) * 1024);
              f32x4 a = (f32x4){bflo(v1.x) - lam * bflo(v2.x), bfhi(v1.x) - lam * bfhi(v2.x), bflo(v1.y) - lam * bflo(v2.y), bfhi(v1.y) - lam * bfhi(v2.y)};
              f32x4 b = (f32x4){bflo(v1.z) - lam * bflo(v2.z), bfhi(v1.z) - lam * bfhi(v2.z), bflo(v1.w) - lam * bflo(v2.w), bfhi(v1.w) - lam * bfhi(v2.w)};
              float ss = sq4(a) + sq4(b); ss += __shfl_xor(ss, 1); ss += __shfl_xor(ss, 2); ss += __shfl_xor(ss, 4); ss += __shfl_xor(ss, 8);
              const float r = rsqrtf(ss * (1.0f / 128.0f) + EPS);
              *(u32x4*)(Yp + (size_t)(i * RPI) * 1024) = pack8(a * g0 * r, b * g1 * r); }
      } }
    AT_BAR();
#undef DMA_K
#undef DMA_V
#undef AT_CLOSE
}

template <int NKS, int ND, bool MLA>
__device__ __forceinline__ void attn_unit_iw2(const UnitP& P, LAS unsigned char* lds, const float* __restrict__ rope, const float* __restrict__ gq) {
    typedef Cfg<NKS, ND, 4> C;
    int tid = threadIdx.x; asm volatile("" : "+v"(tid));
    const int lane = tid & 63, r32 = lane & 31, hi = lane >> 5; const int wid = __builtin_amdgcn_readfirstlane(tid >> 6);
    const int grp = wid >> 2, q0 = P.qb * 256, NT = 4 * P.qb + 4, tmax = 4 * P.qb + (wid >> 1);
    bf16x8 qr[NKS];
    { const bf16_t* Qw = P.Q + (size_t)(P.rowbase + q0 + wid * 32 + r32) * P.ldq + hi * 8;
      if constexpr (MLA) {
        float qf[NKS][8]; float ss = 0.f;
#pragma unroll
        for (int d0 = 0; d0 < NKS; ++d0) { const bf16x8 raw = *(const bf16x8*)(Qw + d0 * 16);
#pragma unroll
            for (int j = 0; j < 8; ++j) { qf[d0][j] = bf2f(raw[j]); ss += qf[d0][j] * qf[d0][j]; } }
        ss += __shfl_xor(ss, 32);
        const float r = rsqrtf(ss * (1.0f / 96.0f) + EPS);
#pragma unroll
        for (int d0 = 0; d0 < NKS; ++d0) { const f32x4 g0 = *(const f32x4*)(gq + 16 * d0 + 8 * hi), g1 = *(const f32x4*)(gq + 16 * d0 + 8 * hi + 4);
#pragma unroll
            for (int j = 0; j < 4; ++j) { qf[d0][j] *= r * g0[j]; qf[d0][4 + j] *= r * g1[j]; } }
        const int pos = q0 + wid * 32 + r32; const float* rp = rope + (size_t)pos * 32 + 8 * hi;
        const f32x4 c0 = *(const f32x4*)rp, c1 = *(const f32x4*)(rp + 4), s0 = *(const f32x4*)(rp + 16), s1 = *(const f32x4*)(rp + 20);
#pragma unroll
        for (int j = 0; j < 8; ++j) { const float c = j < 4 ? c0[j & 3] : c1[j & 3], s = j < 4 ? s0[j & 3] : s1[j & 3]; const float a = qf[4][j], b = qf[5][j]; qf[4][j] = a * c - b * s; qf[5][j] = b * c + a * s; }
        const float sc = 0.10206207261596577f * LOG2E;
#pragma unroll
        for (int d0 = 0; d0 < NKS; ++d0) { u32x4 w; w.x = cvtpk(qf[d0][0] * sc, qf[d0][1] * sc); w.y = cvtpk(qf[d0][2] * sc, qf[d0][3] * sc); w.z = cvtpk(qf[d0][4] * sc, qf[d0][5] * sc); w.w = cvtpk(qf[d0][6] * sc, qf[d0][7] * sc);
            qr[d0] = __builtin_bit_cast(bf16x8, w); }
      } else {
#pragma unroll
        for (int d0 = 0; d0 < NKS; ++d0) qr[d0] = *(const bf16x8*)(Qw + d0 * 16);
      } }
    LAS float* wsf = (LAS float*)(lds + C::LDS_WS) + wid * 64;
    const bool fixed_ref = __builtin_amdgcn_readfirstlane(__float_as_int(*P.bound)) < __float_as_int(64.0f) && *P.bound >= 0.f;
    if constexpr (!MLA) { LAS float* tb = (LAS float*)(lds + C::LDS_BIAS); tb[tid] = P.btab[tid]; tb[tid + 512] = P.btab[tid + 512]; }
    asm volatile("s_waitcnt vmcnt(0)" ::: "memory");
    const unsigned lds0 = (unsigned)(size_t)lds;
    const bf16_t* kbase = P.K; const bf16_t* vbase = P.V;
    const unsigned koff0 = (unsigned)(wid * 1024 + lane * 16), koff1 = (unsigned)((8 + (wid & 3)) * 1024 + lane * 16);
    const unsigned kdst0 = lds0 + C::LDS_K + wid * 1024, kdst1 = lds0 + C::LDS_K + (8 + (wid & 3)) * 1024;
    const unsigned voff0 = (unsigned)(wid * 1024 + lane * 16), voff1 = voff0 + 8192u;
    const unsigned vdst0 = lds0 + C::LDS_V + wid * 1024, vdst1 = vdst0 + 8192;
    const size_t ktile = (size_t)C::KSLOT / 2, vtile = (size_t)C::VSLOT / 2;
#define DMA_K(t, slotoff) do { const bf16_t* kb_ = kbase + (size_t)(t) * ktile; glds16(kb_, koff0, (unsigned)__builtin_amdgcn_readfirstlane(kdst0 + (slotoff))); \
        if constexpr (C::NKD == 2) glds16(kb_, koff1, (unsigned)__builtin_amdgcn_readfirstlane(kdst1 + (slotoff))); } while (0)
#define DMA_V(t, slotoff) do { const bf16_t* vb_ = vbase + (size_t)(t) * vtile; glds16(vb_, voff0, (unsigned)__builtin_amdgcn_readfirstlane(vdst0 + (slotoff))); \
        if constexpr (C::NVD == 2) glds16(vb_, voff1, (unsigned)__builtin_amdgcn_readfirstlane(vdst1 + (slotoff))); } while (0)
    const lds_cptr kp0 = (lds_cptr)lds + C::LDS_K + hi * 1024 + r32 * 16;
    const lds_cptr vp0 = (lds_cptr)lds + C::LDS_V + lane * 16;
    DMA_K(0, 0); DMA_K(1, C::KSLOT); DMA_K(2, 2 * C::KSLOT); DMA_V(0, 0);
    static_assert(C::NDMA == 3, "three LDS-DMA pieces per wave per tile");
    AT_WAITBAR(3);
    float l_reg = 0.f; f32x16 o[ND]; f32x16 c0, c1; u32x4 pwc[4], pwn[4];
#pragma unroll
    for (int d = 0; d < ND; ++d) o[d] = f32x16{};
#pragma unroll
    for (int k = 0; k < 4; ++k) { pwc[k] = (u32x4){0u, 0u, 0u, 0u}; pwn[k] = (u32x4){0u, 0u, 0u, 0u}; }
    int ks0 = 0, ks1 = C::KSLOT, ks2 = 2 * C::KSLOT, ks3 = 3 * C::KSLOT;
    s16x4 flo[(ND >= 4) ? 6 : 8], fhi[(ND >= 4) ? 6 : 8];
    int vsm = 2 * C::VSLOT, vs0 = 0, vs1 = C::VSLOT;
    (void)grp; (void)fixed_ref; (void)wsf;
    constexpr int NQK = 2 * NKS, NPV = 4 * ND, NOPS = NQK + NPV, WD = 6;
    static_assert(NPV == 16, "one bf16 pack word per P.V gap");
#define CE(e_) (((e_) < 16) ? c0[(e_) & 15] : c1[(e_) & 15])
#define W_LOAD(i_) do { if ((i_) < NQK) { const bf16x8 kk_ = *(const LAS bf16x8*)(kp_ + ((i_) / 2) * 2048 + ((i_) % 2) * 512); flo[(i_) % WD] = (s16x4){kk_[0], kk_[1], kk_[2], kk_[3]}; fhi[(i_) % WD] = (s16x4){kk_[4], kk_[5], kk_[6], kk_[7]}; } \
        else { const bf16x8 vv_ = *(const LAS bf16x8*)(vp_ + (((i_) - NQK) / 4) * 4096 + (((i_) - NQK) % 4) * 1024); flo[(i_) % WD] = (s16x4){vv_[0], vv_[1], vv_[2], vv_[3]}; fhi[(i_) % WD] = (s16x4){vv_[4], vv_[5], vv_[6], vv_[7]}; } } while (0)
#define W_FRAG(i_) ((bf16x8){flo[(i_) % WD][0], flo[(i_) % WD][1], flo[(i_) % WD][2], flo[(i_) % WD][3], fhi[(i_) % WD][0], fhi[(i_) % WD][1], fhi[(i_) % WD][2], fhi[(i_) % WD][3]})
#define ISSUE_DMA(t_) do { if ((t_) + 3 < NT) DMA_K((t_) + 3, ks3); if ((t_) + 1 < NT) DMA_V((t_) + 1, vs1); } while (0)
#define PREFILL(t_) do { if ((t_) + 1 <= tmax) { const lds_cptr kn_ = kp0 + ks1; _Pragma("unroll") for (int i = 0; i < WD; ++i) { const bf16x8 kk_ = *(const LAS bf16x8*)(kn_ + (i / 2) * 2048 + (i % 2) * 512); flo[i] = (s16x4){kk_[0], kk_[1], kk_[2], kk_[3]}; fhi[i] = (s16x4){kk_[4], kk_[5], kk_[6], kk_[7]}; } } } while (0)
#define BIAS(t_) do { if constexpr (!MLA) { const int dmin_ = q0 + wid * 32 - 64 * (t_) - 63; \
        if (dmin_ < 559) { const LAS float* tb_ = (const LAS float*)(lds + C::LDS_BIAS) + (dmin_ + r32 + 126 - 4 * hi); \
            _Pragma("unroll") for (int r = 0; r < 16; ++r) { const int kk_ = (r & 3) + 8 * (r >> 2); c0[r] += tb_[-kk_]; c1[r] += tb_[-kk_ - 32]; } } } } while (0)
#define EXPW(w_) do { if ((w_) < 8) { c0[(2 * (w_)) & 15] = __builtin_amdgcn_exp2f(c0[(2 * (w_)) & 15]); c0[(2 * (w_) + 1) & 15] = __builtin_amdgcn_exp2f(c0[(2 * (w_) + 1) & 15]); } \
        else { c1[(2 * (w_)) & 15] = __builtin_amdgcn_exp2f(c1[(2 * (w_)) & 15]); c1[(2 * (w_) + 1) & 15] = __builtin_amdgcn_exp2f(c1[(2 * (w_) + 1) & 15]); } } while (0)
#define PACKW(PWN_, w_) do { const float a_ = CE(2 * (w_)), b_ = CE(2 * (w_) + 1); sacc_ += a_ + b_; PWN_[(w_) / 4][(w_) % 4] = cvtpk(a_, b_); } while (0)
#define STEP(t_, PWC_, PWN_) do { \
        const lds_cptr kp_ = kp0 + ks0, vp_ = vp0 + vsm; \
        __builtin_amdgcn_sched_barrier(0); \
        _Pragma("unroll") for (int g = 0; g < NQK; ++g) { const bf16x8 f_ = W_FRAG(g); \
            if ((g & 1) == 0) c0 = (g / 2 == 0) ? __builtin_amdgcn_mfma_f32_32x32x16_bf16(f_, qr[0], (f32x16){}, 0, 0, 0) : __builtin_amdgcn_mfma_f32_32x32x16_bf16(f_, qr[g / 2], c0, 0, 0, 0); \
            else c1 = (g / 2 == 0) ? __builtin_amdgcn_mfma_f32_32x32x16_bf16(f_, qr[0], (f32x16){}, 0, 0, 0) : __builtin_amdgcn_mfma_f32_32x32x16_bf16(f_, qr[g / 2], c1, 0, 0, 0); \
            if (g + WD < NOPS) W_LOAD(g + WD); \
            if (g == 1) { if ((t_) + 3 < NT) DMA_K((t_) + 3, ks3); } \
            if (g == 3) { if ((t_) + 1 < NT) DMA_V((t_) + 1, vs1); } \
            __builtin_amdgcn_sched_barrier(0); } \
        BIAS(t_); \
        __builtin_amdgcn_sched_barrier(0); \
        float sacc_ = 0.f; \
        _Pragma("unroll") for (int h = 0; h < NPV; ++h) { const bf16x8 f_ = W_FRAG(NQK + h); \
            o[h / 4] = __builtin_amdgcn_mfma_f32_32x32x16_bf16(__builtin_bit_cast(bf16x8, PWC_[h % 4]), f_, o[h / 4], 0, 0, 0); \
            if (NQK + h + WD < NOPS) W_LOAD(NQK + h + WD); \
            EXPW(h); if (h >= 1) PACKW(PWN_, h - 1); \
            asm volatile("" : "+v"(sacc_)); \
            __builtin_amdgcn_sched_barrier(0); } \
        PACKW(PWN_, 15); l_reg += sacc_; \
        PREFILL(t_); \
    } while (0)
#define DRAIN() do { f32x16 d0_ = f32x16{}, d1_ = f32x16{}; const f32x16 z_ = f32x16{}; mfma_slot<NKS, ND, true, false>(o, d0_, d1_, pwc, qr, z_, kp0 + ks0, vp0 + vsm); } while (0)
#define AT_CLOSE(t_) do { const int cnt_ = (((t_) + 3 < NT) ? C::NKD : 0) + (((t_) + 1 < NT) ? C::NVD : 0); \
        if (cnt_ == 3) { AT_WAITBAR_NL(3); } else if (cnt_ == 2) { AT_WAITBAR_NL(2); } else if (cnt_ == 1) { AT_WAITBAR_NL(1); } else { AT_WAITBAR_NL(0); } } while (0)
#define ROTATE() do { const int k_ = ks0; ks0 = ks1; ks1 = ks2; ks2 = ks3; ks3 = k_; const int v_ = vsm; vsm = vs0; vs0 = vs1; vs1 = v_; } while (0)
#define PW_ADVANCE() do { _Pragma("unroll") for (int k = 0; k < 4; ++k) pwc[k] = pwn[k]; } while (0)
    { ISSUE_DMA(0);
      const f32x16 z_ = f32x16{};
      mfma_slot<NKS, ND, false, true>(o, c0, c1, pwc, qr, z_, kp0 + ks0, vp0 + vsm);
      BIAS(0);
      float sacc_ = 0.f;
#pragma unroll
      for (int w = 0; w < 16; ++w) { EXPW(w); PACKW(pwc, w); }
      l_reg += sacc_;
      PREFILL(0);
      AT_CLOSE(0); ROTATE(); }
    int t = 1; const int tlast = tmax < NT - 1 ? tmax : NT - 1;
#pragma unroll 1
    for (; t + 1 <= tlast; t += 2) {
        STEP(t, pwc, pwn); AT_CLOSE(t); ROTATE();
        STEP(t + 1, pwn, pwc); AT_CLOSE(t + 1); ROTATE();
    }
    if (t <= tlast) { STEP(t, pwc, pwn); PW_ADVANCE(); AT_CLOSE(t); ROTATE(); ++t; }
    if (t < NT) { ISSUE_DMA(t); DRAIN(); AT_CLOSE(t); ROTATE(); ++t; }
#pragma unroll 1
    for (; t < NT; ++t) { ISSUE_DMA(t); AT_CLOSE(t); ROTATE(); }
    if (tmax == NT - 1) { DRAIN(); }
#undef CE
#undef W_LOAD
#undef W_FRAG
#undef ISSUE_DMA
#undef PREFILL
#undef BIAS
#undef EXPW
#undef PACKW
#undef STEP
#undef DRAIN
#undef ROTATE
#undef PW_ADVANCE
    { auto rr = __builtin_amdgcn_permlane32_swap(__float_as_uint(l_reg), __float_as_uint(l_reg), false, false); l_reg = __uint_as_float(rr[0]) + __uint_as_float(rr[1]); }
    if (hi == 0) wsf[32 + r32] = l_reg;
    asm volatile("s_waitcnt lgkmcnt(0)" ::: "memory");
    { int le = lane; asm volatile("" : "+v"(le));
      const int r32e = le & 31, hie = le >> 5;
      LAS bf16_t* stg = (LAS bf16_t*)(lds + C::LDS_OST + wid * C::OSTW);
      constexpr int RW = ND * 32;
#pragma unroll
      for (int r = 0; r < 16; ++r) { const int orow = (r & 3) + 8 * (r >> 2); const float rl = __builtin_amdgcn_rcpf(wsf[32 + 4 * hie + orow]);
#pragma unroll
          for (int d0 = 0; d0 < ND; ++d0) { const unsigned w = cvtpk(o[d0][r] * rl, 0.f); stg[(4 * hie + r32e) + orow * RW + d0 * 32 + (RW - 1) * 4 * hie] = (bf16_t)(w & 0xffffu); } }
      asm volatile("s_waitcnt lgkmcnt(0)" ::: "memory");
      constexpr int CPR = ND * 4, RPI = 64 / CPR;
      const int rowl = le / CPR, ch = le % CPR;
      const LAS bf16_t* sp = stg + rowl * RW + ch * 8;
      bf16_t* Ow = P.O + (size_t)(P.rowbase + q0 + wid * 32 + rowl) * P.ldo + ch * 8;
      if (MLA || P.O1 == nullptr) {
#pragma unroll
          for (int i = 0; i < ND * 2; ++i) { const u32x4 v = *(const LAS u32x4*)(sp + i * RPI * RW); *(u32x4*)(Ow + (size_t)(i * RPI) * P.ldo) = v; }
      } else {
          const float lam = *P.lamp; const f32x4 g0 = *(const f32x4*)(P.gout + ch * 8) * 0.8f, g1 = *(const f32x4*)(P.gout + ch * 8 + 4) * 0.8f;
          const bf16_t* O1p = P.O1 + (size_t)(P.rowbase + q0 + wid * 32 + rowl) * 1024 + ch * 8; bf16_t* Yp = P.Yc + (size_t)(P.rowbase + q0 + wid * 32 + rowl) * 1024 + ch * 8;
#pragma unroll
          for (int i = 0; i < ND * 2; ++i) { const u32x4 v2 = *(const LAS u32x4*)(sp + i * RPI * RW); const u32x4 v1 = *(const u32x4*)(O1p + (size_t)(i * RPI) * 1024);
              f32x4 a = (f32x4){bflo(v1.x) - lam * bflo(v2.x), bfhi(v1.x) - lam * bfhi(v2.x), bflo(v1.y) - lam * bflo(v2.y), bfhi(v1.y) - lam * bfhi(v2.y)};
              f32x4 b = (f32x4){bflo(v1.z) - lam * bflo(v2.z), bfhi(v1.z) - lam * bfhi(v2.z), bflo(v1.w) - lam * bflo(v2.w), bfhi(v1.w) - lam * bfhi(v2.w)};
              float ss = sq4(a) + sq4(b); ss += __shfl_xor(ss, 1); ss += __shfl_xor(ss, 2); ss += __shfl_xor(ss, 4); ss += __shfl_xor(ss, 8);
              const float r = rsqrtf(ss * (1.0f / 128.0f) + EPS);
              *(u32x4*)(Yp + (size_t)(i * RPI) * 1024) = pack8(a * g0 * r, b * g1 * r); }
      } }
    AT_BAR();
#undef DMA_K
#undef DMA_V
#undef AT_CLOSE
}
}

constexpr int NWAVES = 8;
#ifndef IW_MLA
#define IW_MLA 1
#endif
#ifndef IW_DIFF
#define IW_DIFF 1
#endif
constexpr int N_PHASES = 10;
#ifndef MK_N_LAUNCHES
#define MK_N_LAUNCHES 1
#endif
constexpr size_t MiB = 1u << 20;
constexpr size_t WS_CTL = 0, CTL_ZERO_BYTES = 64 * 1024;
constexpr size_t WS_WIN = 1 * MiB;
constexpr size_t WS_WUP = 5 * MiB;
constexpr size_t WS_WOUT = 7 * MiB;
constexpr size_t WS_WG = 9 * MiB;
constexpr size_t WS_WU = 15 * MiB;
constexpr size_t WS_WD = 21 * MiB;
constexpr size_t WS_WPG = 27 * MiB;
constexpr size_t WS_WPP = 29 * MiB;
constexpr size_t WS_ROPE = 30 * MiB;
constexpr size_t WS_BTAB = 31 * MiB;
constexpr size_t WS_SSQ = 32 * MiB;
constexpr size_t WS_SSKV = 33 * MiB;
constexpr size_t WS_KRSS = 34 * MiB;
constexpr size_t WS_KRR = 35 * MiB;
constexpr size_t WS_SS1 = 40 * MiB;
constexpr size_t WS_SS2 = 43 * MiB;
constexpr size_t WS_PB = 48 * MiB;
constexpr size_t WS_XN = 64 * MiB;
constexpr size_t WS_Z = 128 * MiB;
constexpr size_t WS_DKI = 192 * MiB;
constexpr size_t WS_DVI = 224 * MiB;
constexpr size_t WS_QR = 256 * MiB;
constexpr size_t WS_KM = 304 * MiB;
constexpr size_t WS_VM = 352 * MiB;
constexpr size_t WS_Y = 384 * MiB;
constexpr size_t WS_OD = 448 * MiB;
constexpr size_t WS_X1B = WS_XN;
constexpr size_t WS_G = 128 * MiB;
constexpr size_t WS_ACT = 304 * MiB;
constexpr size_t WS_X2B = 128 * MiB;
constexpr size_t WS_PR = 64 * MiB;
constexpr size_t WS_END = 512 * MiB;
constexpr int CW_BAR = 1024;
constexpr int RING_BYTES = 131072, LDS_BYTES = 155648, MISC_OFF = LDS_BYTES - 256;
static_assert(attn::Cfg<4, 4, 4>::LDS_END <= MISC_OFF && attn::Cfg<6, 2, 4>::LDS_END <= MISC_OFF && MISC_OFF + 256 <= 160 * 1024, "attention LDS map");

typedef GAS unsigned gu32;
#define VM_WAIT() asm volatile("s_waitcnt vmcnt(0)" ::: "memory")
#define LDS_WAIT() asm volatile("s_waitcnt lgkmcnt(0)" ::: "memory")

#define XB_TMO      128
#define XB_XCNT(j)  (256  + 64 * (j))
#define XB_XSUB(j)  (1280 + 64 * (j))
#define XB_XGEN(j)  (2304 + 64 * (j))
#define XB_TOP      3328
#define XB_TOPGEN   3392
#define XCD_BAR_WORDS 3456
#define XB_SPIN_CAP (1u << 18)
__device__ __forceinline__ unsigned xb_ld(unsigned* p)              { return __hip_atomic_load(p, __ATOMIC_RELAXED, __HIP_MEMORY_SCOPE_AGENT); }
__device__ __forceinline__ unsigned xb_add(unsigned* p, unsigned v) { return __hip_atomic_fetch_add(p, v, __ATOMIC_RELAXED, __HIP_MEMORY_SCOPE_AGENT); }
__device__ __forceinline__ unsigned xb_xcc_id() { return (unsigned)__builtin_amdgcn_s_getreg((3 << 11) | 20) & 0xFu; }
#define XB_SPIN(cond, bar) do { unsigned _sp = 0; while (cond) { __builtin_amdgcn_s_sleep(1); \
    if ((++_sp & 255u) == 0u) { if (xb_ld(&(bar)[XB_TMO])) break; if (_sp > XB_SPIN_CAP) { atomicAdd(&(bar)[XB_TMO], 1u); break; } } } } while (0)
struct XcdBarrier { unsigned* bar; unsigned x; volatile LAS unsigned* st; };
__device__ __forceinline__ XcdBarrier xcd_barrier_post(unsigned* bar, volatile LAS unsigned* st) {
    XcdBarrier b; b.bar = bar; b.x = xb_xcc_id(); b.st = st;
    if (threadIdx.x == 0) (void)xb_add(&bar[XB_XCNT(b.x)], 1u);
    return b;
}
__device__ __forceinline__ void xcd_barrier_complete(unsigned* bar, unsigned x, unsigned& nloc, unsigned& nx) {
    const unsigned G = gridDim.x * gridDim.y * gridDim.z;
    unsigned sum, cnt, mine, sp = 0u;
    for (;;) {
        sum = 0u; cnt = 0u; mine = 0u;
#pragma unroll
        for (unsigned j = 0; j < 16; ++j) { const unsigned c = xb_ld(&bar[XB_XCNT(j)]); sum += c; cnt += (c > 0u) ? 1u : 0u; mine = (j == x) ? c : mine; }
        if (sum == G) break;
        __builtin_amdgcn_s_sleep(1);
        if ((++sp & 255u) == 0u) { if (xb_ld(&bar[XB_TMO])) break; if (sp > XB_SPIN_CAP) { atomicAdd(&bar[XB_TMO], 1u); break; } }
    }
    nloc = mine > 0u ? mine : 1u; nx = cnt > 0u ? cnt : 1u;
}
__device__ __forceinline__ void xcd_barrier(const XcdBarrier& b) {
    asm volatile("s_waitcnt vmcnt(0)" ::: "memory");
    __syncthreads();
    if (threadIdx.x == 0) {
        unsigned* bar = b.bar;
        __builtin_amdgcn_s_waitcnt(0);
        unsigned nloc = b.st[0], nx = b.st[1];
        if (nloc == 0u) { xcd_barrier_complete(bar, b.x, nloc, nx); b.st[0] = nloc; b.st[1] = nx; }
        const unsigned old = xb_add(&bar[XB_XSUB(b.x)], 1u);
        const unsigned gen = old / nloc;
        if (old + 1u == (gen + 1u) * nloc) {
            __builtin_amdgcn_fence(__ATOMIC_RELEASE, "agent");
            asm volatile("s_waitcnt vmcnt(0)" ::: "memory");
            const unsigned og = xb_add(&bar[XB_TOP], 1u);
            const unsigned tg = og / nx;
            if (og + 1u == (tg + 1u) * nx) xb_add(&bar[XB_TOPGEN], 1u);
            else XB_SPIN(xb_ld(&bar[XB_TOPGEN]) == tg, bar);
            __builtin_amdgcn_fence(__ATOMIC_ACQUIRE, "agent");
            xb_add(&bar[XB_XGEN(b.x)], 1u);
            asm volatile("s_waitcnt vmcnt(0)" ::: "memory");
        } else {
            XB_SPIN(xb_ld(&bar[XB_XGEN(b.x)]) == gen, bar);
            __builtin_amdgcn_fence(__ATOMIC_ACQUIRE, "agent");
            asm volatile("s_waitcnt vmcnt(0)" ::: "memory");
        }
    }
    __syncthreads();
}

struct Args { const float* in[28]; float* out; unsigned char* ws; int ph_lo, ph_hi; };

__device__ __forceinline__ float wave_sum(float v) {
#pragma unroll
    for (int o = 1; o < 64; o <<= 1) v += __shfl_xor(v, o);
    return v;
}
__device__ __forceinline__ int t5_bucket(int rel) {
    const int nb = 16, max_exact = 8;
    const int sign_off = rel > 0 ? nb : 0;
    const int n = rel < 0 ? -rel : rel;
    const float nf = (float)(n > 1 ? n : 1);
    int large = max_exact + (int)(logf(nf / 8.0f) / 4.852030263919617f * 8.0f);
    large = large < nb - 1 ? large : nb - 1;
    return sign_off + (n < max_exact ? n : large);
}

__device__ __forceinline__ void wt_item(const float* W, int ldw, int srccol0, int srck0, const float* gain, bf16_t* WT, int ldk, int dstrow0, int dstk0, LAS float* scr, int lane) {
    const int c = lane & 7;
    if (W == nullptr) {
#pragma unroll
        for (int j = 0; j < 4; ++j) { const int n = (lane >> 3) + 8 * j; *(GAS u32x4*)(WT + (size_t)(dstrow0 + n) * ldk + dstk0 + 8 * c) = (u32x4){0u, 0u, 0u, 0u}; }
        return;
    }
    float wv[32];
#pragma unroll
    for (int i = 0; i < 32; ++i) { const int kk = 2 * i + (lane >> 5); wv[i] = W[(size_t)(srck0 + kk) * ldw + srccol0 + (lane & 31)]; }
    if (gain) {
#pragma unroll
        for (int i = 0; i < 32; ++i) wv[i] *= gain[srck0 + 2 * i + (lane >> 5)];
    }
#pragma unroll
    for (int i = 0; i < 32; ++i) scr[(2 * i + (lane >> 5)) * 33 + (lane & 31)] = wv[i];
    LDS_WAIT(); asm volatile("" ::: "memory");
#pragma unroll
    for (int j = 0; j < 4; ++j) { const int n = (lane >> 3) + 8 * j; const LAS float* s = scr + (8 * c) * 33 + n;
        u32x4 o; o.x = cvtpk(s[0 * 33], s[1 * 33]); o.y = cvtpk(s[2 * 33], s[3 * 33]); o.z = cvtpk(s[4 * 33], s[5 * 33]); o.w = cvtpk(s[6 * 33], s[7 * 33]);
        *(GAS u32x4*)(WT + (size_t)(dstrow0 + n) * ldk + dstk0 + 8 * c) = o; }
    LDS_WAIT(); asm volatile("" ::: "memory");
}

__device__ __forceinline__ int win_src_col(int b32) {
    const int pn = b32 >> 3, q = b32 & 7, bj = q >> 2, wc = q & 3;
    if (pn == 0) return OFF_Q_LAT + 32 * q;
    if (pn == 1) return bj == 0 ? OFF_KV_LAT + 32 * wc : (wc == 0 ? OFF_K_ROPE : -1);
    if (pn < 4) return OFF_DIFF_Q + 64 * (4 * (pn - 2) + wc) + 32 * bj;
    if (pn < 6) return OFF_DIFF_K + 64 * (4 * (pn - 4) + wc) + 32 * bj;
    return OFF_DIFF_V + 256 * (pn - 6) + 32 * q;
}


typedef const __attribute__((address_space(4))) Args* KArgs;
#define PHASE_PTRS() \
    KArgs ap = (KArgs)__builtin_amdgcn_kernarg_segment_ptr(); asm volatile("" : "+s"(ap)); \
    unsigned char* const ws = ap->ws; float* const out = ap->out; (void)out; \
    const float* const x = ap->in[0]; const float* const p_in = ap->in[1]; const float* const attn_norm_g = ap->in[2]; const float* const w_in = ap->in[3]; \
    const float* const q_lat_norm_g = ap->in[4]; const float* const w_uq = ap->in[5]; const float* const kv_lat_norm_g = ap->in[6]; const float* const w_ukv = ap->in[7]; \
    const float* const mla_q_norm_g = ap->in[8]; const float* const mla_k_norm_g = ap->in[9]; const float* const diff_q_norm_g = ap->in[10]; const float* const diff_k_norm_g = ap->in[11]; \
    const float* const lq1 = ap->in[12]; const float* const lk1 = ap->in[13]; const float* const lq2 = ap->in[14]; const float* const lk2 = ap->in[15]; \
    const float* const diff_out_norm_g = ap->in[16]; const float* const rel_bias = ap->in[17]; const float* const w_out = ap->in[18]; const float* const ffn_norm_g = ap->in[19]; \
    const float* const w_gate = ap->in[20]; const float* const w_up = ap->in[21]; const float* const conv_w = ap->in[22]; const float* const conv_b = ap->in[23]; const float* const w_down = ap->in[24]; \
    const float* const ple_norm_g = ap->in[25]; const float* const w_ple_gate = ap->in[26]; const float* const w_ple_proj = ap->in[27]; \
    bf16_t* const WIN = (bf16_t*)(ws + WS_WIN); bf16_t* const WUP = (bf16_t*)(ws + WS_WUP); bf16_t* const WUKV = (bf16_t*)(ws + WS_WUP + 512 * 1024); bf16_t* const WOUT = (bf16_t*)(ws + WS_WOUT); bf16_t* const WG = (bf16_t*)(ws + WS_WG); \
    bf16_t* const WU = (bf16_t*)(ws + WS_WU); bf16_t* const WD = (bf16_t*)(ws + WS_WD); bf16_t* const WPG = (bf16_t*)(ws + WS_WPG); bf16_t* const WPP = (bf16_t*)(ws + WS_WPP); \
    float* const ROPE = (float*)(ws + WS_ROPE); float* const BTAB = (float*)(ws + WS_BTAB); \
    float* const SSQ = (float*)(ws + WS_SSQ); float* const SSKV = (float*)(ws + WS_SSKV); float* const KRSS = (float*)(ws + WS_KRSS); float* const KRR = (float*)(ws + WS_KRR); \
    float* const SS1 = (float*)(ws + WS_SS1); float* const SS2 = (float*)(ws + WS_SS2); \
    bf16_t* const PB = (bf16_t*)(ws + WS_PB); bf16_t* const XN = (bf16_t*)(ws + WS_XN); bf16_t* const Z = (bf16_t*)(ws + WS_Z); bf16_t* const QR = (bf16_t*)(ws + WS_QR); \
    bf16_t* const KM = (bf16_t*)(ws + WS_KM); bf16_t* const VM = (bf16_t*)(ws + WS_VM); bf16_t* const DKI = (bf16_t*)(ws + WS_DKI); bf16_t* const DVI = (bf16_t*)(ws + WS_DVI); bf16_t* const Y = (bf16_t*)(ws + WS_Y); bf16_t* const OD = (bf16_t*)(ws + WS_OD); \
    bf16_t* const X1B = (bf16_t*)out; bf16_t* const GT = (bf16_t*)(ws + WS_G); bf16_t* const ACT = (bf16_t*)(ws + WS_ACT); bf16_t* const X2B = (bf16_t*)(ws + WS_X2B); bf16_t* const PRB = (bf16_t*)(ws + WS_PR); \
    (void)x; (void)p_in; (void)attn_norm_g; (void)w_in; (void)q_lat_norm_g; (void)w_uq; (void)kv_lat_norm_g; (void)w_ukv; (void)mla_q_norm_g; (void)mla_k_norm_g; (void)diff_q_norm_g; (void)diff_k_norm_g; \
    (void)lq1; (void)lk1; (void)lq2; (void)lk2; (void)diff_out_norm_g; (void)rel_bias; (void)w_out; (void)ffn_norm_g; (void)w_gate; (void)w_up; (void)conv_w; (void)conv_b; (void)w_down; (void)ple_norm_g; (void)w_ple_gate; (void)w_ple_proj; \
    (void)WIN; (void)WUP; (void)WUKV; (void)WOUT; (void)WG; (void)WU; (void)WD; (void)WPG; (void)WPP; (void)ROPE; (void)BTAB; (void)SSQ; (void)SSKV; (void)KRSS; (void)KRR; (void)SS1; (void)SS2; (void)PB; (void)XN; (void)Z; (void)QR; (void)KM; (void)VM; (void)DKI; (void)DVI; (void)Y; (void)OD; (void)X1B; (void)GT; (void)ACT; (void)X2B; (void)PRB

__global__ void __launch_bounds__(NWAVES * 64, 2) mk_fwd(Args args) {
    extern __shared__ __attribute__((aligned(16))) unsigned char lds_raw[];
    LAS unsigned char* lds = (LAS unsigned char*)lds_raw;
    volatile LAS unsigned* MISC = (volatile LAS unsigned*)(lds + MISC_OFF);
    const int tid = threadIdx.x, lane = tid & 63, wave = __builtin_amdgcn_readfirstlane(tid >> 6);
    const int G = gridDim.x, bx = blockIdx.x;
    const int vcu = (G % 8 == 0) ? (bx % 8) * (G / 8) + bx / 8 : bx;
    gu32* ctl = (gu32*)(args.ws + WS_CTL);
    if (tid < 64) MISC[tid] = 0u;
    __syncthreads();
    XcdBarrier bar = xcd_barrier_post((unsigned*)ctl + CW_BAR, MISC + 8);
    const int lo = args.ph_lo, hi_ph = args.ph_hi;
#ifndef PH_MASK
#define PH_MASK 0x3ff
#endif
#define IN(k) (((PH_MASK >> (k)) & 1) && lo <= (k) && (k) < hi_ph)
#define BOTH(k) (IN(k) && IN((k) + 1))
#ifndef REP_MASK
#define REP_MASK 0
#endif
#define NREP(k) (1 + ((REP_MASK >> (k)) & 1))
#define GRID_BAR() xcd_barrier(bar)
    const int gw = vcu * NWAVES + wave, NGW = G * NWAVES;

    if (IN(0)) {
        PHASE_PTRS();
        LAS float* scr = (LAS float*)(lds + wave * 16384);
        constexpr int I_IN = 64 * 16, I_UQ = 24 * 4, I_UKV = 32 * 2, I_OUT = 32 * 16, I_G = 88 * 16, I_U = 88 * 16, I_D = 32 * 44, I_PG = 32 * 16, I_PP = 32 * 4;
        constexpr int NITEMS = I_IN + I_UQ + I_UKV + I_OUT + I_G + I_U + I_PP;
        (void)I_D; (void)I_PG;
        for (int it = gw; it < NITEMS; it += NGW) {
            int r = it;
            if (r < I_IN) { const int nb = r / 16, kb = r % 16; const int sc = win_src_col(nb);
                wt_item(sc < 0 ? nullptr : w_in, IN_COLS, sc, 64 * kb, attn_norm_g, WIN, 1024, 32 * nb, 64 * kb, scr, lane); continue; } r -= I_IN;
            if (r < I_UQ) { wt_item(w_uq, 768, 32 * (r / 4), 64 * (r % 4), q_lat_norm_g, WUP, 256, 32 * (r / 4), 64 * (r % 4), scr, lane); continue; } r -= I_UQ;
            if (r < I_UKV) { const int nb = r / 2, kb = r % 2; const int pn = nb >> 3, q = nb & 7, bj = q >> 2, wc = q & 3;
                int sc; if (pn < 2) sc = 128 * (4 * pn + wc) + 32 * bj; else { const int p0 = 256 * (pn - 2) + 32 * q; sc = 128 * (p0 / 64) + 64 + (p0 % 64); }
                wt_item(w_ukv, 1024, sc, 64 * kb, kv_lat_norm_g, WUKV, 128, 32 * nb, 64 * kb, scr, lane); continue; } r -= I_UKV;
            if (r < I_OUT) { wt_item(w_out, 1024, 32 * (r / 16), 64 * (r % 16), nullptr, WOUT, 1024, 32 * (r / 16), 64 * (r % 16), scr, lane); continue; } r -= I_OUT;
            if (r < I_G) { wt_item(w_gate, D_FF, 32 * (r / 16), 64 * (r % 16), ffn_norm_g, WG, 1024, 32 * (r / 16), 64 * (r % 16), scr, lane); continue; } r -= I_G;
            if (r < I_U) { wt_item(w_up, D_FF, 32 * (r / 16), 64 * (r % 16), ffn_norm_g, WU, 1024, 32 * (r / 16), 64 * (r % 16), scr, lane); continue; } r -= I_U;
            wt_item(w_ple_proj, 1024, 32 * (r / 4), 64 * (r % 4), nullptr, WPP, 256, 32 * (r / 4), 64 * (r % 4), scr, lane);
        }
        for (int m0 = gw * 4; m0 < T_TOK; m0 += NGW * 4) {
            f32x4 v[4][4]; float s[4];
#pragma unroll
            for (int q = 0; q < 4; ++q) { const GAS f32x4* xr = (const GAS f32x4*)(x + (size_t)(m0 + q) * D_MODEL) + lane;
#pragma unroll
                for (int j = 0; j < 4; ++j) v[q][j] = xr[64 * j]; }
#pragma unroll
            for (int q = 0; q < 4; ++q) { s[q] = 0.f;
#pragma unroll
                for (int j = 0; j < 4; ++j) s[q] += sq4(v[q][j]); }
#pragma unroll
            for (int q = 0; q < 4; ++q) { const float r = rsqrtf(wave_sum(s[q]) * (1.0f / D_MODEL) + EPS);
                GAS u32x2* o8 = (GAS u32x2*)(XN + (size_t)(m0 + q) * D_MODEL) + lane;
#pragma unroll
                for (int j = 0; j < 4; ++j) o8[64 * j] = (u32x2){cvtpk(v[q][j][0] * r, v[q][j][1] * r), cvtpk(v[q][j][2] * r, v[q][j][3] * r)}; }
        }
        { const size_t n8 = ((T_TOK / 256) * (D_FF / 256) % G == 0) ? (size_t)T_TOK * PLE_DIM / 8 : 0;
          const size_t gt = (size_t)vcu * (NWAVES * 64) + tid, NGT = (size_t)G * NWAVES * 64;
          for (size_t i = gt; i < n8; i += 4 * NGT) { f32x4 a[4], b[4];
#pragma unroll
              for (int q = 0; q < 4; ++q) { const size_t ii = i + q * NGT; if (ii < n8) { a[q] = *(const GAS f32x4*)(p_in + ii * 8); b[q] = *(const GAS f32x4*)(p_in + ii * 8 + 4); } }
#pragma unroll
              for (int q = 0; q < 4; ++q) { const size_t ii = i + q * NGT; if (ii < n8) *(GAS u32x4*)(PB + ii * 8) = pack8(a[q], b[q]); } }
          for (size_t i = gt; i < (size_t)SEQ * 16; i += NGT) { const int pos = (int)(i >> 4), k = (int)(i & 15); const float inv = powf(10000.0f, -(float)k / 16.0f); const float ang = (float)pos * inv;
              ROPE[(size_t)pos * 32 + k] = cosf(ang); ROPE[(size_t)pos * 32 + 16 + k] = sinf(ang); }
          for (size_t i = gt; i < 4096; i += NGT) { const int h = (int)(i >> 10), k = (int)(i & 1023); BTAB[i] = (rel_bias[t5_bucket(63 - k) * 4 + h] - rel_bias[15 * 4 + h]) * LOG2E; }
          if (gw == 0) {
              const float s1 = wave_sum(lq1[lane] * lk1[lane]), s2 = wave_sum(lq2[lane] * lk2[lane]);
              float mq = fmaxf(fabsf(mla_q_norm_g[lane]), lane < 32 ? fabsf(mla_q_norm_g[64 + lane]) : 0.f), mk = fmaxf(fabsf(mla_k_norm_g[lane]), lane < 32 ? fabsf(mla_k_norm_g[64 + lane]) : 0.f);
              float dq = fabsf(diff_q_norm_g[lane]), dk = fabsf(diff_k_norm_g[lane]), mb = fmaxf(fabsf(rel_bias[lane]), fabsf(rel_bias[64 + lane]));
#pragma unroll
              for (int o = 1; o < 64; o <<= 1) { mq = fmaxf(mq, __shfl_xor(mq, o)); mk = fmaxf(mk, __shfl_xor(mk, o)); dq = fmaxf(dq, __shfl_xor(dq, o)); dk = fmaxf(dk, __shfl_xor(dk, o)); mb = fmaxf(mb, __shfl_xor(mb, o)); }
              if (lane == 0) { BTAB[4096] = expf(s1) - expf(s2) + 0.2f;
                  BTAB[4097] = 96.0f * mq * mk * 0.10206207261596577f * LOG2E;
                  BTAB[4098] = 64.0f * dq * dk * 0.125f * LOG2E + 2.0f * mb * LOG2E; } }
        }
        if (BOTH(0)) GRID_BAR();
    }
    if (IN(1)) for (int rep_ = 0; rep_ < NREP(1); ++rep_) {
        PHASE_PTRS();
        pg8::Gemm g{XN, WIN, T_TOK, 2048, 1024, 1024}; pg8::StaticOrder S; S.init(T_TOK, 2048, G, bx);
        EpiIn E{lds + RING_BYTES, Z, DKI, DVI, SSQ, SSKV, KRR, KRSS, ROPE, diff_q_norm_g, diff_k_norm_g, mla_k_norm_g};
        pg8::gemm_phase(lds, g, S, E);
        if (BOTH(1)) GRID_BAR();
    }
    if (IN(2)) for (int rep_ = 0; rep_ < NREP(2); ++rep_) {
        PHASE_PTRS();
        int kq = 256, kkv = 128; asm volatile("" : "+s"(kq), "+s"(kkv));
        const int hq = G / 2;
        if (bx < hq) { pg8::Gemm g{Z, WUP, T_TOK, 768, kq, ZLD}; IdleOrder S{0, bx, hq, (T_TOK / 256) * 3, 3};
          EpiUp<false> E{lds + RING_BYTES, QR, KM, VM, SSQ, SSKV, KRR, KRSS, mla_k_norm_g}; pg8::gemm_phase(lds, g, S, E); }
        else { pg8::Gemm g{Z + 256, WUKV, T_TOK, 1024, kkv, ZLD}; IdleOrder S{0, bx - hq, G - hq, (T_TOK / 256) * 4, 4};
          EpiUp<true> E{lds + RING_BYTES, QR, KM, VM, SSQ, SSKV, KRR, KRSS, mla_k_norm_g}; pg8::gemm_phase(lds, g, S, E); }
        if (BOTH(2)) GRID_BAR();
    }
    if (IN(3)) {
        PHASE_PTRS();
        const bool att_fixed_mla = BTAB[4097] >= 0.f && BTAB[4097] < 64.0f, att_fixed_diff = BTAB[4098] >= 0.f && BTAB[4098] < 64.0f;
        if (vcu < 256) { const int vu = vcu;
        const int s = vu & 7, bh = vu >> 3;
        for (int i_ = 0; i_ < 4 * NREP(3); ++i_) { const int i = i_ & 3; const int qb = (i == 0) ? s : (i == 1) ? 15 - s : (i == 2) ? 16 + s : 31 - s;
            const int b = bh >> 3, h = bh & 7;
            attn::UnitP P{QR + 96 * h, 768, KM + kimg(12, b * 8 + h, 0, 0, 0), 0, VM + vimg(2, b * 8 + h, 0, 0, 0, 0, 0), 0, Y + 64 * h, 1024, qb, (long)b * SEQ, nullptr, BTAB + 4097, nullptr, nullptr, nullptr, nullptr};
#ifndef NO_MLA
            if (IW_MLA && att_fixed_mla) attn::attn_unit_iw<6, 2, true>(P, lds, ROPE, mla_q_norm_g); else attn::attn_unit<6, 2, true>(P, lds, ROPE, mla_q_norm_g);
#endif
            }
        for (int i_ = 0; i_ < 4 * NREP(4); ++i_) { const int i = i_ & 3; const int half = bh & 1, h = (bh >> 1) & 3, b = bh >> 3, m = i & 1;
            const int qb = (half == 0) ? ((i < 2) ? s : 31 - s) : ((i < 2) ? 8 + s : 23 - s); const int hm = 2 * h + m;
            attn::UnitP P{Z + Z_DQ + 64 * hm, ZLD, DKI + kimg(8, b * 8 + hm, 0, 0, 0), 0, DVI + vimg(4, b * 4 + h, 0, 0, 0, 0, 0), 0, OD + 128 * hm, 1024, qb, (long)b * SEQ, BTAB + 1024 * h, BTAB + 4098,
                          m ? OD + 128 * (2 * h) : nullptr, Y + 512 + 128 * h, diff_out_norm_g, BTAB + 4096};
#ifndef NO_DIFF
            if (IW_DIFF && att_fixed_diff) attn::attn_unit_iw2<4, 4, false>(P, lds, nullptr, nullptr); else attn::attn_unit<4, 4, false>(P, lds, nullptr, nullptr);
#endif
            }
        }
        if (BOTH(3)) GRID_BAR();
    }
    if (IN(5)) for (int rep_ = 0; rep_ < NREP(5); ++rep_) {
        PHASE_PTRS();
        pg8::Gemm g{Y, WOUT, T_TOK, 1024, 1024, 1024}; pg8::StaticOrder S; S.init(T_TOK, 1024, G, bx);
        EpiRes<false> E{x, X1B, SS1};
        pg8::gemm_phase(lds, g, S, E);
        if (BOTH(5)) GRID_BAR();
    }
    if (IN(6)) for (int rep_ = 0; rep_ < NREP(6); ++rep_) {
        PHASE_PTRS();
        pg8::Gemm g{X1B, WG, T_TOK, D_FF, 1024, 1024}; pg8::StaticOrder S; S.init(T_TOK, D_FF, G, bx);
        EpiGate E{GT, SS1};
        pg8::gemm_phase(lds, g, S, E);
        { const int nbusy = (T_TOK / 256) * (D_FF / 256) % G;
          if (nbusy > 0 && bx >= nbusy) { const int ic = bx - nbusy, per = (256 + (G - nbusy) - 1) / (G - nbusy);
              const int u0 = per * ic, u1 = (u0 + per < 256 ? u0 + per : 256);
              if (u0 < 256) { const int r0 = (u0 >> 2) * 256, r1 = ((u1 - 1) >> 2) * 256 + 256; convert_p_rows(p_in, PB, r0, r1 - r0, tid); }
              pg8::Gemm g2{PB, WPP, T_TOK, 1024, 256, 256}; PanelOrder S2{0, ic, per, 256}; EpiBf E2{PRB}; pg8::gemm_phase(lds, g2, S2, E2); } }
        if (BOTH(6)) GRID_BAR();
    }
    if (IN(7)) for (int rep_ = 0; rep_ < NREP(7); ++rep_) {
        PHASE_PTRS();
        pg8::Gemm g{X1B, WU, T_TOK, D_FF, 1024, 1024}; pg8::StaticOrder S; S.init(T_TOK, D_FF, G, bx);
        EpiUpAct E{GT, ACT, SS1, conv_w, conv_b};
        pg8::gemm_phase(lds, g, S, E);
        { const int nbusy = (T_TOK / 256) * (D_FF / 256) % G;
          if (nbusy > 0 && bx >= nbusy) { const int ic = bx - nbusy, per = (256 + (G - nbusy) - 1) / (G - nbusy);
              const int u0 = per * ic, u1 = (u0 + per < 256 ? u0 + per : 256);
              if (u0 < 256) { const int r0 = ((256 + u0) >> 2) * 256, r1 = ((256 + u1 - 1) >> 2) * 256 + 256; convert_p_rows(p_in, PB, r0, r1 - r0, tid); }
              pg8::Gemm g2{PB, WPP, T_TOK, 1024, 256, 256}; PanelOrder S2{256, ic, per, 256}; EpiBf E2{PRB}; pg8::gemm_phase(lds, g2, S2, E2); }
          else if (nbusy == 0) { pg8::Gemm g2{PB, WPP, T_TOK, 1024, 256, 256}; pg8::StaticOrder S2; S2.init(T_TOK, 1024, G, bx); EpiBf E2{PRB}; pg8::gemm_phase(lds, g2, S2, E2); }
          {
            constexpr int J_D = 32 * 44, J_PG = 32 * 16; LAS float* scr = (LAS float*)(lds + wave * 16384);
            const int w0 = nbusy > 0 ? (bx - nbusy) * NWAVES + wave : bx * NWAVES + wave, nw = (nbusy > 0 ? (G - nbusy) : G) * NWAVES;
            if (nbusy == 0 || bx >= nbusy)
                for (int it = w0; it < J_D + J_PG; it += nw) {
                    if (it < J_D) wt_item(w_down, 1024, 32 * (it / 44), 64 * (it % 44), nullptr, WD, D_FF, 32 * (it / 44), 64 * (it % 44), scr, lane);
                    else { const int r = it - J_D; wt_item(w_ple_gate, 1024, 32 * (r / 16), 64 * (r % 16), ple_norm_g, WPG, 1024, 32 * (r / 16), 64 * (r % 16), scr, lane); } } }
        }
        if (BOTH(7)) GRID_BAR();
    }
    if (IN(8)) {
        PHASE_PTRS();
        pg8::Gemm g{ACT, WD, T_TOK, 1024, D_FF, D_FF}; pg8::StaticOrder S; S.init(T_TOK, 1024, G, bx);
        EpiRes<true> E{X1B, X2B, SS2};
        pg8::gemm_phase(lds, g, S, E);
        if (BOTH(8)) GRID_BAR();
    }
    if (IN(9)) {
        PHASE_PTRS();
        { pg8::Gemm g{X2B, WPG, T_TOK, 1024, 1024, 1024}; pg8::StaticOrder S; S.init(T_TOK, 1024, G, bx); EpiPle E{out, X2B, PRB, SS2}; pg8::gemm_phase(lds, g, S, E); }
    }
#undef IN
#undef BOTH
#undef GRID_BAR
}

extern "C" void kernel_launch(void* const* d_in, const int* in_sizes, int n_in, void* d_out, int out_size, void* d_ws, size_t ws_size, hipStream_t stream) {
    static int grid = 0;
    if (grid == 0) {
        if (n_in != 28 || out_size != T_TOK * D_MODEL || ws_size < WS_END) { fprintf(stderr, "kernel_launch: unexpected shapes (n_in %d out %d ws %zu)\n", n_in, out_size, ws_size); grid = -1; return; }
        int dev = 0, cus = 0, per_cu = 0;
        if (hipGetDevice(&dev) != hipSuccess || hipDeviceGetAttribute(&cus, hipDeviceAttributeMultiprocessorCount, dev) != hipSuccess) { grid = -1; return; }
        if (hipFuncSetAttribute((const void*)mk_fwd, hipFuncAttributeMaxDynamicSharedMemorySize, LDS_BYTES) != hipSuccess) { fprintf(stderr, "kernel_launch: hipFuncSetAttribute failed\n"); grid = -1; return; }
        if (hipOccupancyMaxActiveBlocksPerMultiprocessor(&per_cu, (const void*)mk_fwd, NWAVES * 64, LDS_BYTES) != hipSuccess || per_cu < 1) { fprintf(stderr, "kernel_launch: occupancy query says %d blocks per CU\n", per_cu); }
        (void)hipGetLastError();
        grid = cus;
    }
    if (grid < 0) return;
    (void)hipMemsetAsync((char*)d_ws + WS_CTL, 0, CTL_ZERO_BYTES, stream);
    Args a{};
    for (int i = 0; i < 28; ++i) a.in[i] = (const float*)d_in[i];
    a.out = (float*)d_out; a.ws = (unsigned char*)d_ws;
#if MK_N_LAUNCHES == 1
    a.ph_lo = 0; a.ph_hi = N_PHASES;
    void* kargs[] = {&a};
    hipError_t e = hipLaunchCooperativeKernel((const void*)mk_fwd, dim3(grid), dim3(NWAVES * 64), kargs, LDS_BYTES, stream);
    if (e != hipSuccess) fprintf(stderr, "kernel_launch: cooperative launch failed: %s (grid %d)\n", hipGetErrorString(e), grid);
#else
    for (int ph = 0; ph < N_PHASES; ++ph) { a.ph_lo = ph; a.ph_hi = ph + 1; hipLaunchKernelGGL(mk_fwd, dim3(grid), dim3(NWAVES * 64), LDS_BYTES, stream, a); }
#endif
}
```

Before: 1.800 ms.

## Move V transpose from GEMM epilogue to attention LDS transpose reads

The GEMM epilogues that write V (diff V and MLA V) no longer transpose through an LDS scratch with ds_read_tr16. They now store row-major 16x32 pieces straight to the V image. The attention kernels instead read V fragments with transposing LDS reads (vtr) at new per-lane offsets, so the transpose moves from producer to consumer. Separately, the SiLU in the conv-FFN epilogue folds the -log2e scaling into the preloaded conv weights and the norm scale to drop a multiply per element. This uses mov_dpp in place of update_dpp.

```diff
diff --git a/kernel.hip b/kernel.hip
--- a/kernel.hip
+++ b/kernel.hip
@@ -8,7 +8,6 @@
 typedef unsigned short bf16_t;
 typedef short bf16x8 __attribute__((ext_vector_type(8)));
 typedef short s16x4 __attribute__((ext_vector_type(4)));
-typedef short s16x8 __attribute__((ext_vector_type(8)));
 typedef float f32x2 __attribute__((ext_vector_type(2)));
 typedef float f32x4 __attribute__((ext_vector_type(4)));
 typedef float f32x16 __attribute__((ext_vector_type(16)));
@@ -147,17 +146,8 @@
 __device__ __forceinline__ float sq4(const f32x4 a) { return (a[0] * a[0] + a[1] * a[1]) + (a[2] * a[2] + a[3] * a[3]); }
 __device__ __forceinline__ float red_fq(float s) { s += __shfl_xor(s, 16); s += __shfl_xor(s, 32); return s; }
 
-__device__ __forceinline__ void v_piece_store(LAS unsigned char* scr, int fr, int fq, const u32x4 w, bf16_t* piece) {
-    *(LAS u32x4*)(scr + fr * 64 + fq * 16) = w;
-    asm volatile("" ::: "memory");
-    LAS unsigned char* tp = scr + (fq & 1) * 32 + (fr & 3) * 8 + (4 * (fq >> 1) + (fr >> 2)) * 64;
-    const s16x4 lo = __builtin_bit_cast(s16x4, __builtin_amdgcn_ds_read_tr16_b64_v4i16((LAS s16x4*)tp)), hh = __builtin_bit_cast(s16x4, __builtin_amdgcn_ds_read_tr16_b64_v4i16((LAS s16x4*)(tp + 512)));
-    asm volatile("" ::: "memory");
-    *(s16x8*)(piece + (fq * 16 + fr) * 8) = (s16x8){lo[0], lo[1], lo[2], lo[3], hh[0], hh[1], hh[2], hh[3]};
-}
-
 struct EpiIn {
-    LAS unsigned char* vscr; bf16_t* Z; bf16_t* DKI; bf16_t* DVI; float* SSQ; float* SSKV; float* KRR; float* KRSS; const float* rope; const float* gdq; const float* gdk; const float* gmk;
+    bf16_t* Z; bf16_t* DKI; bf16_t* DVI; float* SSQ; float* SSKV; float* KRR; float* KRSS; const float* rope; const float* gdq; const float* gdk; const float* gmk;
     __device__ __forceinline__ void operator()(const AccT& acc, const pg8::Unit& u, int wr, int wc, int fr, int fq) const {
         const int pn = u.pn, row0 = u.pm * 256 + wr * 64 + fr;
         if (pn >= 6) {
@@ -166,8 +156,8 @@
 #pragma unroll
                 for (int m = 0; m < 4; ++m) { const int row = row0 + ai * 128 + m * 16, b = row >> 13, sq = row & (SEQ - 1);
 #pragma unroll
-                    for (int bj = 0; bj < 2; ++bj)
-                        v_piece_store(vscr + (wr * 4 + wc) * 1024, fr, fq, pack8(acc[ai][bj][m][0], acc[ai][bj][m][1]), DVI + vimg(4, b * 4 + 2 * (pn - 6) + bj, sq >> 6, wc, m, 0, 0)); }
+                    for (int bj = 0; bj < 2; ++bj) { const int p = (pn - 6) * 256 + bj * 128 + wc * 32 + 8 * fq;
+                        *(u32x4*)(DVI + vimg(4, b * 4 + (p >> 7), sq >> 6, (p & 127) >> 5, (sq & 63) >> 4, sq & 15, p & 31)) = pack8(acc[ai][bj][m][0], acc[ai][bj][m][1]); } }
         } else if (pn == 0) {
 #pragma unroll
             for (int ai = 0; ai < 2; ++ai)
@@ -218,7 +208,7 @@
 };
 
 template <bool KV> struct EpiUp {
-    LAS unsigned char* vscr; bf16_t* QR; bf16_t* KM; bf16_t* VM; const float* SSQ; const float* SSKV; const float* KRR; const float* KRSS; const float* gmk;
+    bf16_t* QR; bf16_t* KM; bf16_t* VM; const float* SSQ; const float* SSKV; const float* KRR; const float* KRSS; const float* gmk;
     __device__ __forceinline__ void operator()(const AccT& acc, const pg8::Unit& u, int wr, int wc, int fr, int fq) const {
         const int pn = u.pn, row0 = u.pm * 256 + wr * 64 + fr;
         if (!KV || pn >= 2) {
@@ -231,8 +221,8 @@
 #pragma unroll
                     for (int bj = 0; bj < 2; ++bj) { const u32x4 w = pack8(acc[ai][bj][m][0] * r, acc[ai][bj][m][1] * r);
                         if (!KV) *(u32x4*)(QR + (size_t)row * 768 + pn * 256 + bj * 128 + wc * 32 + 8 * fq) = w;
-                        else { const int sq = row & (SEQ - 1);
-                            v_piece_store(vscr + (wr * 4 + wc) * 1024, fr, fq, w, VM + vimg(2, (row >> 13) * 8 + 4 * (pn - 2) + 2 * bj + (wc >> 1), sq >> 6, wc & 1, m, 0, 0)); } }
+                        else { const int p = (pn - 2) * 256 + bj * 128 + wc * 32 + 8 * fq, sq = row & (SEQ - 1);
+                            *(u32x4*)(VM + vimg(2, (row >> 13) * 8 + (p >> 6), sq >> 6, (p & 63) >> 5, (sq & 63) >> 4, sq & 15, p & 31)) = w; } }
                     if (m & 1) asm volatile("" ::: "memory"); }
         } else {
             const int hh = 4 * pn + wc;
@@ -298,7 +288,7 @@
                 for (int bj = 0; bj < 2; ++bj) *(u32x4*)(Gt + (size_t)row * D_FF + col0 + bj * 128) = pack8(acc[ai][bj][m][0] * r, acc[ai][bj][m][1] * r); }
     }
 };
-template <int CTRL> __device__ __forceinline__ unsigned dpp_ror(unsigned v) { return (unsigned)__builtin_amdgcn_update_dpp(0, (int)v, CTRL, 0xf, 0xf, false); }
+template <int CTRL> __device__ __forceinline__ unsigned dpp_ror(unsigned v) { return (unsigned)__builtin_amdgcn_mov_dpp((int)v, CTRL, 0xf, 0xf, false); }
 struct EpiUpAct {
     const bf16_t* Gt; bf16_t* ACT; const float* SS; const float* cw; const float* cb;
     __device__ __forceinline__ void operator()(const AccT& acc, const pg8::Unit& u, int wr, int wc, int fr, int fq) const {
@@ -308,7 +298,7 @@
 #pragma unroll
             for (int h = 0; h < 2; ++h) { const f32x4 a = *(const f32x4*)(cw + col + 4 * h), b = *(const f32x4*)(cw + D_FF + col + 4 * h), c = *(const f32x4*)(cw + 2 * D_FF + col + 4 * h), d = *(const f32x4*)(cb + col + 4 * h);
 #pragma unroll
-                for (int e = 0; e < 4; ++e) { w0[4 * h + e] = a[e]; w1[4 * h + e] = b[e]; w2[4 * h + e] = c[e]; bb[4 * h + e] = d[e]; } }
+                for (int e = 0; e < 4; ++e) { w0[4 * h + e] = -LOG2E * a[e]; w1[4 * h + e] = -LOG2E * b[e]; w2[4 * h + e] = -LOG2E * c[e]; bb[4 * h + e] = -LOG2E * d[e]; } }
 #pragma unroll
             for (int ai = 0; ai < 2; ++ai) { const int strip0 = u.pm * 256 + ai * 128 + wr * 64;
                 const bool seq0 = (strip0 & (SEQ - 1)) == 0;
@@ -318,7 +308,7 @@
 #pragma unroll
                 for (int m = 0; m < 4; ++m) g[m + 1] = *(const u32x4*)(Gt + (size_t)(strip0 + 16 * m + fr) * D_FF + col);
 #pragma unroll
-                for (int m = 0; m < 4; ++m) { const int row = strip0 + 16 * m + fr; const float r = rstd_from16(SS, row, fq);
+                for (int m = 0; m < 4; ++m) { const int row = strip0 + 16 * m + fr; const float r = rstd_from16(SS, row, fq) * (-0.6931471805599453f);
                     float uu[8]; { const f32x4 a = acc[ai][bj][m][0] * r, b = acc[ai][bj][m][1] * r;
 #pragma unroll
                         for (int e = 0; e < 4; ++e) { uu[e] = a[e]; uu[4 + e] = b[e]; } }
@@ -329,8 +319,8 @@
                         const unsigned x0 = (unsigned)__builtin_amdgcn_update_dpp((int)dpp_ror<0x122>(g[m][w]), (int)g[m + 1][w], 0x112, 0xf, 0xf, false);
 #pragma unroll
                         for (int hh = 0; hh < 2; ++hh) { const int e = 2 * w + hh; const float a0 = hh ? bfhi(x0) : bflo(x0), a1 = hh ? bfhi(x1) : bflo(x1), a2 = hh ? bfhi(x2) : bflo(x2);
-                            const float c = bb[e] + w0[e] * a0 + w1[e] * a1 + w2[e] * a2;
-                            o[e] = c * __builtin_amdgcn_rcpf(1.0f + __builtin_amdgcn_exp2f(-c * LOG2E)) * uu[e]; } }
+                            const float t = bb[e] + w0[e] * a0 + w1[e] * a1 + w2[e] * a2;
+                            o[e] = t * __builtin_amdgcn_rcpf(1.0f + __builtin_amdgcn_exp2f(t)) * uu[e]; } }
                     u32x4 wv; wv.x = cvtpk(o[0], o[1]); wv.y = cvtpk(o[2], o[3]); wv.z = cvtpk(o[4], o[5]); wv.w = cvtpk(o[6], o[7]);
                     *(u32x4*)(ACT + (size_t)row * D_FF + col) = wv; } } }
     }
@@ -422,7 +412,7 @@
     typedef Ops<NKS, ND, PV, QK> OP;
     constexpr int AT_D = (ND >= 4) ? 6 : 8;
     s16x4 flo[AT_D], fhi[AT_D];
-#define AT_LOAD(i) do { if (OP::kind(i) == 0) { const bf16x8 vv_ = *(const LAS bf16x8*)(vp + OP::a(i) * 4096 + OP::b(i) * 1024); flo[(i) % AT_D] = (s16x4){vv_[0], vv_[1], vv_[2], vv_[3]}; fhi[(i) % AT_D] = (s16x4){vv_[4], vv_[5], vv_[6], vv_[7]}; } \
+#define AT_LOAD(i) do { if (OP::kind(i) == 0) { flo[(i) % AT_D] = vtr(vp + OP::a(i) * 4096 + OP::b(i) * 1024); fhi[(i) % AT_D] = vtr(vp + OP::a(i) * 4096 + OP::b(i) * 1024 + 512); } \
         else { const bf16x8 kk_ = *(const LAS bf16x8*)(kp + OP::a(i) * 2048 + OP::b(i) * 512); flo[(i) % AT_D] = (s16x4){kk_[0], kk_[1], kk_[2], kk_[3]}; fhi[(i) % AT_D] = (s16x4){kk_[4], kk_[5], kk_[6], kk_[7]}; } } while (0)
 #pragma unroll
     for (int i = 0; i < AT_D && i < OP::N; ++i) AT_LOAD(i);
@@ -489,7 +479,7 @@
 #define DMA_V(t, slotoff) do { const bf16_t* vb_ = vbase + (size_t)(t) * vtile; glds16(vb_, voff0, (unsigned)__builtin_amdgcn_readfirstlane(vdst0 + (slotoff))); \
         if constexpr (C::NVD == 2) glds16(vb_, voff1, (unsigned)__builtin_amdgcn_readfirstlane(vdst1 + (slotoff))); } while (0)
     const lds_cptr kp0 = (lds_cptr)lds + C::LDS_K + hi * 1024 + r32 * 16;
-    const lds_cptr vp0 = (lds_cptr)lds + C::LDS_V + lane * 16;
+    const lds_cptr vp0 = (lds_cptr)lds + C::LDS_V + ((lane >> 4) & 1) * 32 + (lane & 3) * 8 + (4 * hi + ((lane & 15) >> 2)) * 64;
     DMA_K(0, 0); DMA_K(1, C::KSLOT); DMA_V(0, 0);
     static_assert(C::NDMA == 3, "three LDS-DMA pieces per wave per tile");
     if (C::NKD == 2 && grp == 1) { AT_WAITBAR(2); } else { AT_WAITBAR(3); }
@@ -652,7 +642,7 @@
 #define DMA_V(t, slotoff) do { const bf16_t* vb_ = vbase + (size_t)(t) * vtile; glds16(vb_, voff0, (unsigned)__builtin_amdgcn_readfirstlane(vdst0 + (slotoff))); \
         if constexpr (C::NVD == 2) glds16(vb_, voff1, (unsigned)__builtin_amdgcn_readfirstlane(vdst1 + (slotoff))); } while (0)
     const lds_cptr kp0 = (lds_cptr)lds + C::LDS_K + hi * 1024 + r32 * 16;
-    const lds_cptr vp0 = (lds_cptr)lds + C::LDS_V + lane * 16;
+    const lds_cptr vp0 = (lds_cptr)lds + C::LDS_V + ((lane >> 4) & 1) * 32 + (lane & 3) * 8 + (4 * hi + ((lane & 15) >> 2)) * 64;
     DMA_K(0, 0); DMA_K(1, C::KSLOT); DMA_K(2, 2 * C::KSLOT); DMA_V(0, 0);
     static_assert(C::NDMA == 3, "three LDS-DMA pieces per wave per tile");
     AT_WAITBAR(3);
@@ -670,7 +660,7 @@
     static_assert(32 % NPV == 0, "exps split evenly over the P.V gaps");
 #define PE(P0_, P1_, e_) (((e_) < 16) ? P0_[(e_) & 15] : P1_[(e_) & 15])
 #define W_LOAD(i_) do { if ((i_) < NQK) { const bf16x8 kk_ = *(const LAS bf16x8*)(kp_ + ((i_) / 2) * 2048 + ((i_) % 2) * 512); flo[(i_) % WD] = (s16x4){kk_[0], kk_[1], kk_[2], kk_[3]}; fhi[(i_) % WD] = (s16x4){kk_[4], kk_[5], kk_[6], kk_[7]}; } \
-        else { const bf16x8 vv_ = *(const LAS bf16x8*)(vp_ + (((i_) - NQK) / 4) * 4096 + (((i_) - NQK) % 4) * 1024); flo[(i_) % WD] = (s16x4){vv_[0], vv_[1], vv_[2], vv_[3]}; fhi[(i_) % WD] = (s16x4){vv_[4], vv_[5], vv_[6], vv_[7]}; } } while (0)
+        else { flo[(i_) % WD] = vtr(vp_ + (((i_) - NQK) / 4) * 4096 + (((i_) - NQK) % 4) * 1024); fhi[(i_) % WD] = vtr(vp_ + (((i_) - NQK) / 4) * 4096 + (((i_) - NQK) % 4) * 1024 + 512); } } while (0)
 #define W_FRAG(i_) ((bf16x8){flo[(i_) % WD][0], flo[(i_) % WD][1], flo[(i_) % WD][2], flo[(i_) % WD][3], fhi[(i_) % WD][0], fhi[(i_) % WD][1], fhi[(i_) % WD][2], fhi[(i_) % WD][3]})
 #define ISSUE_DMA(t_) do { if ((t_) + 3 < NT) DMA_K((t_) + 3, ks3); if ((t_) + 1 < NT) DMA_V((t_) + 1, vs1); } while (0)
 #define PREFILL(t_) do { if ((t_) + 1 <= tmax) { const lds_cptr kn_ = kp0 + ks1; _Pragma("unroll") for (int i = 0; i < WD; ++i) { const bf16x8 kk_ = *(const LAS bf16x8*)(kn_ + (i / 2) * 2048 + (i % 2) * 512); flo[i] = (s16x4){kk_[0], kk_[1], kk_[2], kk_[3]}; fhi[i] = (s16x4){kk_[4], kk_[5], kk_[6], kk_[7]}; } } } while (0)
@@ -823,7 +813,7 @@
 #define DMA_V(t, slotoff) do { const bf16_t* vb_ = vbase + (size_t)(t) * vtile; glds16(vb_, voff0, (unsigned)__builtin_amdgcn_readfirstlane(vdst0 + (slotoff))); \
         if constexpr (C::NVD == 2) glds16(vb_, voff1, (unsigned)__builtin_amdgcn_readfirstlane(vdst1 + (slotoff))); } while (0)
     const lds_cptr kp0 = (lds_cptr)lds + C::LDS_K + hi * 1024 + r32 * 16;
-    const lds_cptr vp0 = (lds_cptr)lds + C::LDS_V + lane * 16;
+    const lds_cptr vp0 = (lds_cptr)lds + C::LDS_V + ((lane >> 4) & 1) * 32 + (lane & 3) * 8 + (4 * hi + ((lane & 15) >> 2)) * 64;
     DMA_K(0, 0); DMA_K(1, C::KSLOT); DMA_K(2, 2 * C::KSLOT); DMA_V(0, 0);
     static_assert(C::NDMA == 3, "three LDS-DMA pieces per wave per tile");
     AT_WAITBAR(3);
@@ -840,7 +830,7 @@
     static_assert(NPV == 16, "one bf16 pack word per P.V gap");
 #define CE(e_) (((e_) < 16) ? c0[(e_) & 15] : c1[(e_) & 15])
 #define W_LOAD(i_) do { if ((i_) < NQK) { const bf16x8 kk_ = *(const LAS bf16x8*)(kp_ + ((i_) / 2) * 2048 + ((i_) % 2) * 512); flo[(i_) % WD] = (s16x4){kk_[0], kk_[1], kk_[2], kk_[3]}; fhi[(i_) % WD] = (s16x4){kk_[4], kk_[5], kk_[6], kk_[7]}; } \
-        else { const bf16x8 vv_ = *(const LAS bf16x8*)(vp_ + (((i_) - NQK) / 4) * 4096 + (((i_) - NQK) % 4) * 1024); flo[(i_) % WD] = (s16x4){vv_[0], vv_[1], vv_[2], vv_[3]}; fhi[(i_) % WD] = (s16x4){vv_[4], vv_[5], vv_[6], vv_[7]}; } } while (0)
+        else { flo[(i_) % WD] = vtr(vp_ + (((i_) - NQK) / 4) * 4096 + (((i_) - NQK) % 4) * 1024); fhi[(i_) % WD] = vtr(vp_ + (((i_) - NQK) / 4) * 4096 + (((i_) - NQK) % 4) * 1024 + 512); } } while (0)
 #define W_FRAG(i_) ((bf16x8){flo[(i_) % WD][0], flo[(i_) % WD][1], flo[(i_) % WD][2], flo[(i_) % WD][3], fhi[(i_) % WD][0], fhi[(i_) % WD][1], fhi[(i_) % WD][2], fhi[(i_) % WD][3]})
 #define ISSUE_DMA(t_) do { if ((t_) + 3 < NT) DMA_K((t_) + 3, ks3); if ((t_) + 1 < NT) DMA_V((t_) + 1, vs1); } while (0)
 #define PREFILL(t_) do { if ((t_) + 1 <= tmax) { const lds_cptr kn_ = kp0 + ks1; _Pragma("unroll") for (int i = 0; i < WD; ++i) { const bf16x8 kk_ = *(const LAS bf16x8*)(kn_ + (i / 2) * 2048 + (i % 2) * 512); flo[i] = (s16x4){kk_[0], kk_[1], kk_[2], kk_[3]}; fhi[i] = (s16x4){kk_[4], kk_[5], kk_[6], kk_[7]}; } } } while (0)
@@ -1219,7 +1209,7 @@
     if (IN(1)) for (int rep_ = 0; rep_ < NREP(1); ++rep_) {
         PHASE_PTRS();
         pg8::Gemm g{XN, WIN, T_TOK, 2048, 1024, 1024}; pg8::StaticOrder S; S.init(T_TOK, 2048, G, bx);
-        EpiIn E{lds + RING_BYTES, Z, DKI, DVI, SSQ, SSKV, KRR, KRSS, ROPE, diff_q_norm_g, diff_k_norm_g, mla_k_norm_g};
+        EpiIn E{Z, DKI, DVI, SSQ, SSKV, KRR, KRSS, ROPE, diff_q_norm_g, diff_k_norm_g, mla_k_norm_g};
         pg8::gemm_phase(lds, g, S, E);
         if (BOTH(1)) GRID_BAR();
     }
@@ -1228,9 +1218,9 @@
         int kq = 256, kkv = 128; asm volatile("" : "+s"(kq), "+s"(kkv));
         const int hq = G / 2;
         if (bx < hq) { pg8::Gemm g{Z, WUP, T_TOK, 768, kq, ZLD}; IdleOrder S{0, bx, hq, (T_TOK / 256) * 3, 3};
-          EpiUp<false> E{lds + RING_BYTES, QR, KM, VM, SSQ, SSKV, KRR, KRSS, mla_k_norm_g}; pg8::gemm_phase(lds, g, S, E); }
+          EpiUp<false> E{QR, KM, VM, SSQ, SSKV, KRR, KRSS, mla_k_norm_g}; pg8::gemm_phase(lds, g, S, E); }
         else { pg8::Gemm g{Z + 256, WUKV, T_TOK, 1024, kkv, ZLD}; IdleOrder S{0, bx - hq, G - hq, (T_TOK / 256) * 4, 4};
-          EpiUp<true> E{lds + RING_BYTES, QR, KM, VM, SSQ, SSKV, KRR, KRSS, mla_k_norm_g}; pg8::gemm_phase(lds, g, S, E); }
+          EpiUp<true> E{QR, KM, VM, SSQ, SSKV, KRR, KRSS, mla_k_norm_g}; pg8::gemm_phase(lds, g, S, E); }
         if (BOTH(2)) GRID_BAR();
     }
     if (IN(3)) {
```

Result: no change. 1.800 ms (-0.0%).
